# Kernel tuning notes

Measured on AMD Instinct MI355X. Metric: run time of the kernel, lower is better.

The kernel has to match this reference:

```python
"""Hybrid diffusion / flow-matching backbone over latent tokens with an un-noised context prefix.

Inputs:
  x      (BATCH, SEQ, D_MODEL)      noisy latent tokens of a flattened grid (row = t // GRID_W, col = t % GRID_W)
  c      (BATCH, D_MODEL)           conditioning vector (timestep + pooled condition)
  ctx    (BATCH, CTX_LEN, D_MODEL)  context tokens, processed by the same layer weights
  c_ctx  (D_MODEL,)                 learned constant conditioning vector for the context tokens
  plus per-layer parameters (stacked over layers of the same kind).
Output:
  (BATCH, SEQ, D_MODEL) final-RMSNorm latent stream.

Layer l: adaLN-modulated macaron pair of half-step SwiGLU FFNs around one token-mixing sub-layer.
  even l: [bidirectional chunkwise retention (RetNet) | bidirectional S5 diagonal SSM + GLU] as parallel
          head groups sharing one combined input projection and one output projection.
  odd  l: 2-D neighbourhood attention (NATTEN) with learned 2-D relative position bias, latent queries
          also attending to all context keys in the same softmax.
Context tokens only read context tokens; latent tokens read context + latent.
"""
import math
import jax, jax.numpy as jnp
from jax import lax
import numpy as np

D_MODEL = 1024
BATCH = 4
SEQ = 4096
DEPTH = 2

GRID_W = 64
CTX_LEN = 256
N_MOD = 9
D_FF = 2816
EPS = 1e-6
ROPE_BASE = 10000.0
RET_WIDTH = D_MODEL // 2
RET_HEADS = 4
RET_HEAD_DIM = RET_WIDTH // RET_HEADS
RET_CHUNK = 128
S5_WIDTH = D_MODEL - RET_WIDTH
S5_GROUP = 16
S5_GROUPS = S5_WIDTH // S5_GROUP
S5_STATE = 64
S5_DT_MIN = 0.001
S5_DT_MAX = 0.1
AB_IN_WIDTH = 4 * RET_WIDTH + S5_WIDTH
NA_HEADS = 16
NA_HEAD_DIM = D_MODEL // NA_HEADS
NA_KH_MAX = 8
NA_KW = 16
NA_QBLOCK_W = 16
NA_KSPAN_W = 2 * NA_KW
NEG_INF = -1e30


def rms_norm(x, g):
    xf = x.astype(jnp.float32)
    y = xf * lax.rsqrt(jnp.mean(xf * xf, axis=-1, keepdims=True) + EPS)
    return (y * g.astype(jnp.float32)).astype(x.dtype)


def modulate(x, g, shift, scale):
    return rms_norm(x, g) * (1 + scale) + shift


def swiglu(h, w1, w2):
    a, b = jnp.split(h @ w1, 2, axis=-1)
    return (jax.nn.silu(a) * b) @ w2


def axial_rope(x, row, col):
    dh = x.shape[-1]
    half = dh // 2
    quarter = half // 2
    inv = ROPE_BASE ** (-jnp.arange(0, half, 2, dtype=jnp.float32) / half)

    def rot(xp, pos):
        ang = pos.astype(jnp.float32)[:, None] * inv[None, :]
        cos = jnp.cos(ang)[None, :, None, :].astype(x.dtype)
        sin = jnp.sin(ang)[None, :, None, :].astype(x.dtype)
        x1, x2 = xp[..., :quarter], xp[..., quarter:]
        return jnp.concatenate([x1 * cos - x2 * sin, x2 * cos + x1 * sin], axis=-1)

    return jnp.concatenate([rot(x[..., :half], row), rot(x[..., half:], col)], axis=-1)


def retention_scan(q, k, v, log_gamma, s0):
    """Chunkwise-recurrent retention in one direction.
    q, k (B,H,L,dk), v (B,H,L,dv) float32; log_gamma (H,); s0 (B,H,dk,dv) initial state.
    Returns output (B,H,L,dv) and final state (B,H,dk,dv)."""
    B, H, L, dk = q.shape
    dv = v.shape[-1]
    C = RET_CHUNK
    N = L // C
    qc = q.reshape(B, H, N, C, dk)
    kc = k.reshape(B, H, N, C, dk)
    vc = v.reshape(B, H, N, C, dv)
    pos = jnp.arange(C, dtype=jnp.float32)
    lg = log_gamma[:, None]
    diff = pos[:, None] - pos[None, :]
    dmask = jnp.where(diff >= 0, jnp.exp(lg[:, :, None] * jnp.maximum(diff, 0.0)), 0.0)
    inner = jnp.einsum('bhnid,bhnjd->bhnij', qc, kc) * dmask[None, :, None]
    o_inner = jnp.einsum('bhnij,bhnje->bhnie', inner, vc)
    k_w = jnp.exp(lg * (C - 1 - pos))
    kv = jnp.einsum('bhnjd,bhnje->nbhde', kc * k_w[None, :, None, :, None], vc)
    chunk_decay = jnp.exp(log_gamma * C)[None, :, None, None]

    def step(s, kv_n):
        return chunk_decay * s + kv_n, s

    s_final, s_prev = lax.scan(step, s0, kv)
    q_w = jnp.exp(lg * (pos + 1.0))
    o_cross = jnp.einsum('bhnid,nbhde->bhnie', qc * q_w[None, :, None, :, None], s_prev)
    return (o_inner + o_cross).reshape(B, H, L, dv), s_final


def retention_mixer(q_l, k_l, v_l, g_l, q_c, k_c, v_c, g_c, decay_logit, row, col, need_ctx):
    """Bidirectional multi-scale retention. Latent scans start from the context final state of the same direction."""
    def heads(t):
        return t.reshape(t.shape[0], t.shape[1], RET_HEADS, RET_HEAD_DIM)

    def tr(t):
        return jnp.swapaxes(t, 1, 2).astype(jnp.float32)

    kscale = RET_HEAD_DIM ** -0.5
    ql = tr(axial_rope(heads(q_l), row, col))
    kl = tr(axial_rope(heads(k_l), row, col) * kscale)
    vl = tr(heads(v_l))
    qc = tr(heads(q_c))
    kc = tr(heads(k_c) * kscale)
    vc = tr(heads(v_c))
    log_gamma = jax.nn.log_sigmoid(decay_logit.astype(jnp.float32))
    s0 = jnp.zeros((q_l.shape[0], RET_HEADS, RET_HEAD_DIM, RET_HEAD_DIM), jnp.float32)

    def flip(t):
        return jnp.flip(t, axis=2)

    oc_f, sc_f = retention_scan(qc, kc, vc, log_gamma[0], s0)
    oc_b, sc_b = retention_scan(flip(qc), flip(kc), flip(vc), log_gamma[1], s0)
    ol_f, _ = retention_scan(ql, kl, vl, log_gamma[0], sc_f)
    ol_b, _ = retention_scan(flip(ql), flip(kl), flip(vl), log_gamma[1], sc_b)

    def finish(o, g):
        o = o * lax.rsqrt(jnp.mean(o * o, axis=-1, keepdims=True) + EPS)
        Bo, Ho, Lo, do = o.shape
        o = jnp.swapaxes(o, 1, 2).reshape(Bo, Lo, Ho * do)
        return (o * jax.nn.silu(g.astype(jnp.float32))).astype(g.dtype)

    y_l = finish(ol_f + flip(ol_b), g_l)
    y_c = finish(oc_f + flip(oc_b), g_c) if need_ctx else None
    return y_l, y_c


def _ssm_combine(e1, e2):
    a1, b1 = e1
    a2, b2 = e2
    return a1 * a2, a2 * b1 + b2


def ssm_scan(lam_bar, bu):
    a = jnp.broadcast_to(lam_bar, bu.shape)
    _, xs = lax.associative_scan(_ssm_combine, (a, bu), axis=1)
    return xs


def s5_mixer(u_lat, u_ctx, lam_re, lam_im, log_dt, b_re, b_im, c_re, c_im, d_skip, glu_w, glu_b, need_ctx):
    """Bidirectional S5: groups of 16 channels drive a 64-dim complex diagonal state (ZOH), y = Re(C x) + D u, GLU."""
    B, L, _ = u_lat.shape
    Lc = u_ctx.shape[1]
    ul = u_lat.astype(jnp.float32).reshape(B, L, S5_GROUPS, S5_GROUP)
    uc = u_ctx.astype(jnp.float32).reshape(B, Lc, S5_GROUPS, S5_GROUP)
    dsk = d_skip.astype(jnp.float32).reshape(S5_GROUPS, S5_GROUP)
    ys_l = dsk * ul
    ys_c = dsk * uc
    for direction in range(2):
        lam = lax.complex(jnp.minimum(lam_re[direction].astype(jnp.float32), -1e-4),
                          lam_im[direction].astype(jnp.float32))
        dt = jnp.exp(log_dt[direction].astype(jnp.float32))[:, None]
        lam_bar = jnp.exp(lam * dt)
        b_bar = ((lam_bar - 1.0) / lam)[..., None] * lax.complex(
            b_re[direction].astype(jnp.float32), b_im[direction].astype(jnp.float32))
        c_mat = lax.complex(c_re[direction].astype(jnp.float32), c_im[direction].astype(jnp.float32))
        if direction == 0:
            order = lambda t: t
        else:
            order = lambda t: jnp.flip(t, axis=1)
        bu_c = jnp.einsum('gpk,blgk->blgp', b_bar, order(uc).astype(jnp.complex64))
        x_c = ssm_scan(lam_bar, bu_c)
        bu_l = jnp.einsum('gpk,blgk->blgp', b_bar, order(ul).astype(jnp.complex64))
        bu_l = bu_l.at[:, 0].add(lam_bar * x_c[:, -1])
        x_l = ssm_scan(lam_bar, bu_l)
        ys_l = ys_l + order(jnp.einsum('gkp,blgp->blgk', c_mat, x_l).real)
        if need_ctx:
            ys_c = ys_c + order(jnp.einsum('gkp,blgp->blgk', c_mat, x_c).real)

    def glu(y, Ly):
        y = jax.nn.gelu(y.reshape(B, Ly, S5_WIDTH))
        y = y * jax.nn.sigmoid(y @ glu_w.astype(jnp.float32) + glu_b.astype(jnp.float32))
        return y.astype(u_lat.dtype)

    y_l = glu(ys_l, L)
    y_c = glu(ys_c, Lc) if need_ctx else None
    return y_l, y_c


def ab_mixer(h_lat, h_ctx, w_in, w_out, decay_logit, lam_re, lam_im, log_dt, b_re, b_im,
             c_re, c_im, d_skip, glu_w, glu_b, row, col, need_ctx):
    """Even layer: one combined input projection -> retention heads | S5 groups -> concat -> one output projection."""
    cuts = [RET_WIDTH, 2 * RET_WIDTH, 3 * RET_WIDTH, 4 * RET_WIDTH]
    ql, kl, vl, gl, ul = jnp.split(h_lat @ w_in, cuts, axis=-1)
    qc, kc, vc, gc, uc = jnp.split(h_ctx @ w_in, cuts, axis=-1)
    r_l, r_c = retention_mixer(ql, kl, vl, gl, qc, kc, vc, gc, decay_logit, row, col, need_ctx)
    s_l, s_c = s5_mixer(ul, uc, lam_re, lam_im, log_dt, b_re, b_im, c_re, c_im, d_skip, glu_w, glu_b, need_ctx)
    y_l = jnp.concatenate([r_l, s_l], axis=-1) @ w_out
    y_c = (jnp.concatenate([r_c, s_c], axis=-1) @ w_out) if need_ctx else None
    return y_l, y_c


def na_mixer(h_lat, h_ctx, w_qkv, w_o, rpb, need_ctx):
    """Odd layer: 2-D neighbourhood attention (min(8,ROWS) x 16 clamped window) + all context keys in one softmax."""
    B, S, _ = h_lat.shape
    rows = S // GRID_W
    kh = min(NA_KH_MAX, rows)
    H, dh = NA_HEADS, NA_HEAD_DIM
    scale = dh ** -0.5
    q, k, v = jnp.split(h_lat @ w_qkv, 3, axis=-1)
    qc, kc, vc = jnp.split(h_ctx @ w_qkv, 3, axis=-1)
    q_g = q.reshape(B, rows, GRID_W, H, dh) * scale
    k_g = k.reshape(B, rows, GRID_W, H, dh)
    v_g = v.reshape(B, rows, GRID_W, H, dh)
    k_c = kc.reshape(B, -1, H, dh)
    v_c = vc.reshape(B, -1, H, dh)
    n_cb = GRID_W // NA_QBLOCK_W
    row_start = jnp.clip(jnp.arange(rows) - kh // 2, 0, rows - kh)
    qcol = np.arange(GRID_W).reshape(n_cb, NA_QBLOCK_W)
    kcol0 = np.clip(np.arange(n_cb) * NA_QBLOCK_W - NA_KW // 2, 0, GRID_W - NA_KSPAN_W)
    kcol = kcol0[:, None] + np.arange(NA_KSPAN_W)
    wstart = np.clip(qcol - NA_KW // 2, 0, GRID_W - NA_KW)
    kc3 = kcol[:, None, :]
    col_valid = jnp.asarray((kc3 >= wstart[..., None]) & (kc3 < wstart[..., None] + NA_KW))
    col_rel = np.clip(kc3 - qcol[..., None], -(NA_KW - 1), NA_KW - 1) + NA_KW - 1
    bias_cols = rpb.astype(jnp.float32)[:, :, col_rel]
    n_loc = kh * NA_KSPAN_W

    def row_block(args):
        r, r0, q_r = args
        k_rows = lax.dynamic_slice_in_dim(k_g, r0, kh, axis=1)
        v_rows = lax.dynamic_slice_in_dim(v_g, r0, kh, axis=1)
        k_blk = k_rows[:, :, kcol]
        v_blk = v_rows[:, :, kcol]
        qb = q_r.reshape(B, n_cb, NA_QBLOCK_W, H, dh)
        s_loc = jnp.einsum('bjqhd,bijlhd->bhjqil', qb, k_blk).astype(jnp.float32)
        rel_r = r0 + jnp.arange(kh) - r + NA_KH_MAX - 1
        bias = jnp.moveaxis(bias_cols[:, rel_r], 1, 3)
        s_loc = jnp.where(col_valid[:, :, None, :], s_loc + bias, NEG_INF)
        s_ctx = jnp.einsum('bjqhd,bkhd->bhjqk', qb, k_c).astype(jnp.float32)
        s = jnp.concatenate([s_loc.reshape(B, H, n_cb, NA_QBLOCK_W, n_loc), s_ctx], axis=-1)
        p = jax.nn.softmax(s, axis=-1).astype(v_g.dtype)
        p_loc = p[..., :n_loc].reshape(B, H, n_cb, NA_QBLOCK_W, kh, NA_KSPAN_W)
        p_ctx = p[..., n_loc:]
        o = (jnp.einsum('bhjqil,bijlhd->bjqhd', p_loc, v_blk)
             + jnp.einsum('bhjqk,bkhd->bjqhd', p_ctx, v_c))
        return o.reshape(B, GRID_W, H * dh)

    o = lax.map(row_block, (jnp.arange(rows), row_start, jnp.moveaxis(q_g, 1, 0)))
    y_l = jnp.moveaxis(o, 0, 1).reshape(B, S, H * dh) @ w_o
    y_c = None
    if need_ctx:
        q_cc = qc.reshape(B, -1, H, dh) * scale
        s = jnp.einsum('bqhd,bkhd->bhqk', q_cc, k_c).astype(jnp.float32)
        p = jax.nn.softmax(s, axis=-1).astype(v_c.dtype)
        oc = jnp.einsum('bhqk,bkhd->bqhd', p, v_c)
        y_c = oc.reshape(B, -1, H * dh) @ w_o
    return y_l, y_c


def setup_inputs(seed: int = 0) -> dict:
    key = jax.random.key(seed)
    ks = jax.random.split(key, 32)
    n_even = (DEPTH + 1) // 2
    n_odd = DEPTH // 2
    nrm = jax.random.normal
    D, F = D_MODEL, D_FF
    x = nrm(ks[0], (BATCH, SEQ, D), jnp.float32)
    c = nrm(ks[1], (BATCH, D), jnp.float32)
    ctx = nrm(ks[2], (BATCH, CTX_LEN, D), jnp.float32)
    c_ctx = nrm(ks[3], (D,), jnp.float32)
    w_mod = nrm(ks[4], (DEPTH, D, N_MOD * D), jnp.float32) * (0.5 * D ** -0.5)
    b_mod = nrm(ks[5], (DEPTH, N_MOD * D), jnp.float32) * 0.02
    norm_g = 1.0 + 0.02 * nrm(ks[6], (DEPTH, 3, D), jnp.float32)
    ffn_w1 = nrm(ks[7], (DEPTH, 2, D, 2 * F), jnp.float32) * D ** -0.5
    ffn_w2 = nrm(ks[8], (DEPTH, 2, F, D), jnp.float32) * F ** -0.5
    w_in_ab = nrm(ks[9], (n_even, D, AB_IN_WIDTH), jnp.float32) * D ** -0.5
    w_out_ab = nrm(ks[10], (n_even, D, D), jnp.float32) * D ** -0.5
    base_logit = jnp.log(2.0 ** (5.0 + jnp.arange(RET_HEADS, dtype=jnp.float32)) - 1.0)
    ret_decay_logit = base_logit + 0.01 * nrm(ks[11], (n_even, 2, RET_HEADS), jnp.float32)
    gp = (n_even, 2, S5_GROUPS, S5_STATE)
    s5_lam_re = -0.5 + 0.01 * nrm(ks[12], gp, jnp.float32)
    s5_lam_im = math.pi * jnp.arange(S5_STATE, dtype=jnp.float32) + 0.01 * nrm(ks[13], gp, jnp.float32)
    s5_log_dt = jax.random.uniform(ks[14], (n_even, 2, S5_GROUPS), jnp.float32,
                                   math.log(S5_DT_MIN), math.log(S5_DT_MAX))
    bsh = (n_even, 2, S5_GROUPS, S5_STATE, S5_GROUP)
    s5_b_re = nrm(ks[15], bsh, jnp.float32) * (2 * S5_GROUP) ** -0.5
    s5_b_im = nrm(ks[16], bsh, jnp.float32) * (2 * S5_GROUP) ** -0.5
    csh = (n_even, 2, S5_GROUPS, S5_GROUP, S5_STATE)
    s5_c_re = nrm(ks[17], csh, jnp.float32) * (2 * S5_STATE) ** -0.5
    s5_c_im = nrm(ks[18], csh, jnp.float32) * (2 * S5_STATE) ** -0.5
    s5_d = nrm(ks[19], (n_even, S5_WIDTH), jnp.float32)
    s5_glu_w = nrm(ks[20], (n_even, S5_WIDTH, S5_WIDTH), jnp.float32) * S5_WIDTH ** -0.5
    s5_glu_b = 0.02 * nrm(ks[21], (n_even, S5_WIDTH), jnp.float32)
    na_w_qkv = nrm(ks[22], (n_odd, D, 3 * D), jnp.float32) * D ** -0.5
    na_w_o = nrm(ks[23], (n_odd, D, D), jnp.float32) * D ** -0.5
    na_rpb = 0.02 * nrm(ks[24], (n_odd, NA_HEADS, 2 * NA_KH_MAX - 1, 2 * NA_KW - 1), jnp.float32)
    final_g = 1.0 + 0.02 * nrm(ks[25], (D,), jnp.float32)
    return {"x": x, "c": c, "ctx": ctx, "c_ctx": c_ctx, "w_mod": w_mod, "b_mod": b_mod,
            "norm_g": norm_g, "ffn_w1": ffn_w1, "ffn_w2": ffn_w2, "w_in_ab": w_in_ab,
            "w_out_ab": w_out_ab, "ret_decay_logit": ret_decay_logit, "s5_lam_re": s5_lam_re,
            "s5_lam_im": s5_lam_im, "s5_log_dt": s5_log_dt, "s5_b_re": s5_b_re, "s5_b_im": s5_b_im,
            "s5_c_re": s5_c_re, "s5_c_im": s5_c_im, "s5_d": s5_d, "s5_glu_w": s5_glu_w,
            "s5_glu_b": s5_glu_b, "na_w_qkv": na_w_qkv, "na_w_o": na_w_o, "na_rpb": na_rpb,
            "final_g": final_g}


def reference(x, c, ctx, c_ctx, w_mod, b_mod, norm_g, ffn_w1, ffn_w2, w_in_ab, w_out_ab,
              ret_decay_logit, s5_lam_re, s5_lam_im, s5_log_dt, s5_b_re, s5_b_im, s5_c_re, s5_c_im,
              s5_d, s5_glu_w, s5_glu_b, na_w_qkv, na_w_o, na_rpb, final_g):
    S = x.shape[1]
    t = jnp.arange(S)
    row = t // GRID_W
    col = t % GRID_W
    h = x
    hc = ctx
    sc = jax.nn.silu(c)
    scc = jax.nn.silu(c_ctx)
    for layer in range(DEPTH):
        last = layer == DEPTH - 1
        i = layer // 2
        ml = jnp.split((sc @ w_mod[layer] + b_mod[layer])[:, None, :], N_MOD, axis=-1)
        mc = jnp.split((scc @ w_mod[layer] + b_mod[layer])[None, None, :], N_MOD, axis=-1)
        h = h + 0.5 * ml[2] * swiglu(modulate(h, norm_g[layer, 0], ml[0], ml[1]), ffn_w1[layer, 0], ffn_w2[layer, 0])
        hc = hc + 0.5 * mc[2] * swiglu(modulate(hc, norm_g[layer, 0], mc[0], mc[1]), ffn_w1[layer, 0], ffn_w2[layer, 0])
        a_l = modulate(h, norm_g[layer, 1], ml[3], ml[4])
        a_c = modulate(hc, norm_g[layer, 1], mc[3], mc[4])
        if layer % 2 == 0:
            y_l, y_c = ab_mixer(a_l, a_c, w_in_ab[i], w_out_ab[i], ret_decay_logit[i], s5_lam_re[i],
                                s5_lam_im[i], s5_log_dt[i], s5_b_re[i], s5_b_im[i], s5_c_re[i], s5_c_im[i],
                                s5_d[i], s5_glu_w[i], s5_glu_b[i], row, col, not last)
        else:
            y_l, y_c = na_mixer(a_l, a_c, na_w_qkv[i], na_w_o[i], na_rpb[i], not last)
        h = h + ml[5] * y_l
        h = h + 0.5 * ml[8] * swiglu(modulate(h, norm_g[layer, 2], ml[6], ml[7]), ffn_w1[layer, 1], ffn_w2[layer, 1])
        if not last:
            hc = hc + mc[5] * y_c
            hc = hc + 0.5 * mc[8] * swiglu(modulate(hc, norm_g[layer, 2], mc[6], mc[7]), ffn_w1[layer, 1], ffn_w2[layer, 1])
    return rms_norm(h, final_g)
```

## Files before the change

kernel.hip:

```cpp
#include <hip/hip_runtime.h>
#include <hip/hip_cooperative_groups.h>
#include <cstdio>
#include <cstdint>
namespace cg = cooperative_groups;

constexpr int DM = 1024, NB = 4, SEQ = 4096, CTXL = 256, FF = 2816, NMOD = 9;
constexpr int ML = NB * SEQ, MC = NB * CTXL, MT = ML + MC;
constexpr int MODW = NMOD * DM;
constexpr float EPS = 1e-6f;

namespace pg8 {
#define PG8_LAS __attribute__((address_space(3)))
typedef unsigned short bf16_t;
typedef short bf16x8 __attribute__((ext_vector_type(8)));
typedef float f32x4 __attribute__((ext_vector_type(4)));
typedef unsigned u32x4 __attribute__((ext_vector_type(4)));
constexpr int BM = 256, BK = 64, HALF = 128, HTB = HALF * BK * 2  , STAGE_BYTES = 8 * HTB, NXCD = 8, WGM = 8;

__host__ __device__ __forceinline__ int lds_byte(int r, int c) { const int st = (r >> 4) * 2 + (c >> 5), rr = r & 15, cc = c & 31, ob = rr * 64 + cc * 2; return st * 1024 + (ob ^ (((ob >> 9) & 1) << 5)); }
__host__ __device__ __forceinline__ void stage_rc(int b, int& R, int& C) { const int st = b / 1024, sb = b % 1024, swz = sb ^ (((sb >> 9) & 1) << 5); R = (st >> 1) * 16 + swz / 64; C = (st & 1) * 32 + (swz % 64) / 2; }
__host__ __device__ __forceinline__ int perm32(int rho) { const int n = rho >> 4, i = rho & 15; return 8 * (i >> 2) + 4 * n + (i & 3); }

struct Unit { int pm, pn, k0, nt, split; };
struct Gemm { const bf16_t* A; const bf16_t* Bt; int M, N, K; };

struct StaticOrder {
    int nM, nN, nwg, G, c, ntk;
    __host__ __device__ void init(int M, int N, int G_, int c_, int K_ = 0) { nM = M / BM; nN = N / BM; nwg = nM * nN; G = G_; c = c_; ntk = K_ / BK; }
    __host__ __device__ bool next(int i, Unit& u) const {
        const long L = (long)i * G + c; if (L >= nwg) return false;
        int wgid = (int)L; { const int q = nwg / NXCD, r = nwg % NXCD, xcd = wgid % NXCD, off = wgid / NXCD; wgid = (xcd < r ? xcd * (q + 1) : r * (q + 1) + (xcd - r) * q) + off; }
        const int nig = WGM * nN, gid = wgid / nig, fm = gid * WGM, gsz = (nM - fm) < WGM ? (nM - fm) : WGM;
        u.pm = fm + ((wgid % nig) % gsz); u.pn = (wgid % nig) / gsz; u.k0 = 0; u.nt = ntk; u.split = 0; return true;
    }
    __device__ __forceinline__ void a_ready(const Unit&) const {}
    __device__ __forceinline__ void done(const Unit&) const {}
};

struct SplitCtxOrder {
    StaticOrder lat; int nN, nsplit, ntp, npieces, G, c;
    __host__ __device__ void init(int MLAT, int MCTX, int N, int K, int G_, int c_, int nsplit_) { lat.init(MLAT, N, G_, c_, K); nN = N / BM; nsplit = nsplit_; ntp = (K / BK) / nsplit_; npieces = (MCTX / BM) * nN * nsplit_; G = G_; c = c_; }
    __host__ __device__ bool next(int i, Unit& u) const {
        const long L = (long)i * G + c;
        if (L < lat.nwg) return lat.next(i, u);
        const int q = (int)(L - lat.nwg); if (q >= npieces) return false;
        const int ks = q % nsplit, t = q / nsplit; u.pn = t % nN; u.pm = lat.nM + t / nN; u.k0 = ks * ntp; u.nt = ntp; u.split = 1; return true;
    }
    __device__ __forceinline__ void a_ready(const Unit&) const {}
    __device__ __forceinline__ void done(const Unit&) const {}
};

__device__ __forceinline__ unsigned cvt_pk_bf16(float lo, float hi) { unsigned r; asm volatile("v_cvt_pk_bf16_f32 %0, %1, %2" : "=v"(r) : "v"(lo), "v"(hi)); return r; }
__device__ __forceinline__ float bf_lo(unsigned w) { return __uint_as_float(w << 16); }
__device__ __forceinline__ float bf_hi(unsigned w) { return __uint_as_float(w & 0xffff0000u); }
__device__ __forceinline__ float fsilu(float a) { return a * __builtin_amdgcn_rcpf(1.0f + __expf(-a)); }
__device__ __forceinline__ float fsigmoid(float a) { return __builtin_amdgcn_rcpf(1.0f + __expf(-a)); }

struct EpiSwiglu {
    static constexpr bool PERM = true, AFTER_DRAIN = false;
    bf16_t* O; int ldo;
    __device__ __forceinline__ void operator()(const f32x4 (&acc)[2][2][4][2], const Unit& u, int wr, int wc, int fr, int fq) const {
        const int row0 = u.pm * BM + wr * 64 + fr, col0 = u.pn * HALF + wc * 32 + 8 * fq;
#pragma unroll
        for (int ai = 0; ai < 2; ++ai)
#pragma unroll
            for (int m = 0; m < 4; ++m) {
                bf16_t* rowp = O + (size_t)(row0 + ai * HALF + m * 16) * ldo + col0;
                float h[8];
#pragma unroll
                for (int n = 0; n < 2; ++n)
#pragma unroll
                    for (int i = 0; i < 4; ++i) { const float a = acc[ai][0][m][n][i], b = acc[ai][1][m][n][i]; h[4 * n + i] = fsilu(a) * b; }
                u32x4 w; w.x = cvt_pk_bf16(h[0], h[1]); w.y = cvt_pk_bf16(h[2], h[3]); w.z = cvt_pk_bf16(h[4], h[5]); w.w = cvt_pk_bf16(h[6], h[7]);
                *(u32x4*)rowp = w;
            }
    }
};

struct EpiResid {
    static constexpr bool PERM = false, AFTER_DRAIN = false;
    const float* rin_lat; const float* rin_ctx; float* rout_lat; float* rout_ctx; const float* gate; float* part; float gs;
    __device__ __forceinline__ void operator()(const f32x4 (&acc)[2][2][4][2], const Unit& u, int wr, int wc, int fr, int fq) const {
        const bool lat = u.pm < (ML / BM);
        const int bidx = lat ? (u.pm >> 4) : 4;
        const float* gp = gate + (size_t)bidx * MODW;
        const float* ri = lat ? rin_lat + (size_t)u.pm * BM * DM : rin_ctx + (size_t)(u.pm - ML / BM) * BM * DM;
        float* ro = lat ? rout_lat + (size_t)u.pm * BM * DM : rout_ctx + (size_t)(u.pm - ML / BM) * BM * DM;
        const int col0 = u.pn * BM + wc * 32 + 4 * fq;
        f32x4 gv[2][2];
#pragma unroll
        for (int bj = 0; bj < 2; ++bj)
#pragma unroll
            for (int n = 0; n < 2; ++n) gv[bj][n] = *(const f32x4*)(gp + col0 + bj * HALF + n * 16) * gs;
#pragma unroll
        for (int ai = 0; ai < 2; ++ai)
#pragma unroll
            for (int m = 0; m < 4; ++m) {
                const size_t off = (size_t)(ai * HALF + wr * 64 + m * 16 + fr) * DM + col0;
#pragma unroll
                for (int bj = 0; bj < 2; ++bj)
#pragma unroll
                    for (int n = 0; n < 2; ++n) {
                        if (u.split) { float* o = part + ((size_t)(u.k0 / u.nt) * MC + (size_t)(u.pm - ML / BM) * BM) * DM + off + bj * HALF + n * 16; *(f32x4*)o = gv[bj][n] * acc[ai][bj][m][n]; }
                        else { const f32x4 r = *(const f32x4*)(ri + off + bj * HALF + n * 16); *(f32x4*)(ro + off + bj * HALF + n * 16) = r + gv[bj][n] * acc[ai][bj][m][n]; } }
            }
    }
};

struct EpiWin {
    static constexpr bool PERM = true, AFTER_DRAIN = false;
    bf16_t* QKVG; bf16_t* U; const float* rope;
    __device__ __forceinline__ void operator()(const f32x4 (&acc)[2][2][4][2], const Unit& u, int wr, int wc, int fr, int fq) const {
        const int row0 = u.pm * BM + wr * 64 + fr;
        if (u.pn >= 4) {
            bf16_t* base = u.pn < 8 ? QKVG + u.pn * BM : U + (u.pn - 8) * BM; const int ld = u.pn < 8 ? 2048 : 512;
            const int col0 = wc * 32 + 8 * fq;
#pragma unroll
            for (int ai = 0; ai < 2; ++ai)
#pragma unroll
                for (int m = 0; m < 4; ++m) { bf16_t* rowp = base + (size_t)(row0 + ai * HALF + m * 16) * ld + col0;
#pragma unroll
                    for (int bj = 0; bj < 2; ++bj) { const f32x4 v0 = acc[ai][bj][m][0], v1 = acc[ai][bj][m][1];
                        u32x4 w; w.x = cvt_pk_bf16(v0[0], v0[1]); w.y = cvt_pk_bf16(v0[2], v0[3]); w.z = cvt_pk_bf16(v1[0], v1[1]); w.w = cvt_pk_bf16(v1[2], v1[3]);
                        *(u32x4*)(rowp + bj * HALF) = w; } }
        } else {
            const bool lat = u.pm < (ML / BM);
            const float sc = u.pn >= 2 ? 0.08838834764831845f : 1.0f;
            const int hh = wc >> 1, rot = wc & 1, f0 = 8 * fq;
            const int dcol = u.pn * BM + 128 * hh + 64 * rot + f0;
#pragma unroll
            for (int ai = 0; ai < 2; ++ai)
#pragma unroll
                for (int m = 0; m < 4; ++m) {
                    const int row = row0 + ai * HALF + m * 16;
                    float y1[8], y2[8];
                    const int t = row & (SEQ - 1), pos = rot ? (t & 63) : (t >> 6);
                    const float* rp = rope + (size_t)(pos * 32 + f0) * 2;
#pragma unroll
                    for (int n = 0; n < 2; ++n) {
                        f32x4 cs0 = (f32x4){1.f, 0.f, 1.f, 0.f}, cs1 = cs0;
                        if (lat) { cs0 = *(const f32x4*)(rp + 8 * n); cs1 = *(const f32x4*)(rp + 8 * n + 4); }
                        const f32x4 x1 = acc[ai][0][m][n], x2 = acc[ai][1][m][n];
                        y1[4 * n + 0] = (x1[0] * cs0[0] - x2[0] * cs0[1]) * sc; y2[4 * n + 0] = (x2[0] * cs0[0] + x1[0] * cs0[1]) * sc;
                        y1[4 * n + 1] = (x1[1] * cs0[2] - x2[1] * cs0[3]) * sc; y2[4 * n + 1] = (x2[1] * cs0[2] + x1[1] * cs0[3]) * sc;
                        y1[4 * n + 2] = (x1[2] * cs1[0] - x2[2] * cs1[1]) * sc; y2[4 * n + 2] = (x2[2] * cs1[0] + x1[2] * cs1[1]) * sc;
                        y1[4 * n + 3] = (x1[3] * cs1[2] - x2[3] * cs1[3]) * sc; y2[4 * n + 3] = (x2[3] * cs1[2] + x1[3] * cs1[3]) * sc;
                    }
                    bf16_t* rowp = QKVG + (size_t)row * 2048 + dcol;
                    u32x4 w; w.x = cvt_pk_bf16(y1[0], y1[1]); w.y = cvt_pk_bf16(y1[2], y1[3]); w.z = cvt_pk_bf16(y1[4], y1[5]); w.w = cvt_pk_bf16(y1[6], y1[7]);
                    *(u32x4*)rowp = w;
                    w.x = cvt_pk_bf16(y2[0], y2[1]); w.y = cvt_pk_bf16(y2[2], y2[3]); w.z = cvt_pk_bf16(y2[4], y2[5]); w.w = cvt_pk_bf16(y2[6], y2[7]);
                    *(u32x4*)(rowp + 32) = w;
                }
        }
    }
};

struct EpiGlu {
    static constexpr bool PERM = true, AFTER_DRAIN = false;
    const bf16_t* YS; bf16_t* YM; const float* bias;
    __device__ __forceinline__ void operator()(const f32x4 (&acc)[2][2][4][2], const Unit& u, int wr, int wc, int fr, int fq) const {
        const int row0 = u.pm * BM + wr * 64 + fr, col0 = u.pn * BM + wc * 32 + 8 * fq;
        f32x4 bv[2][2];
#pragma unroll
        for (int bj = 0; bj < 2; ++bj)
#pragma unroll
            for (int n = 0; n < 2; ++n) bv[bj][n] = *(const f32x4*)(bias + col0 + bj * HALF + 4 * n);
#pragma unroll
        for (int ai = 0; ai < 2; ++ai)
#pragma unroll
            for (int m = 0; m < 4; ++m) { const int row = row0 + ai * HALF + m * 16;
#pragma unroll
                for (int bj = 0; bj < 2; ++bj) {
                    const u32x4 yv = *(const u32x4*)(YS + (size_t)row * 512 + col0 + bj * HALF);
                    const f32x4 z0 = acc[ai][bj][m][0] + bv[bj][0], z1 = acc[ai][bj][m][1] + bv[bj][1];
                    u32x4 w;
                    w.x = cvt_pk_bf16(bf_lo(yv.x) * fsigmoid(z0[0]), bf_hi(yv.x) * fsigmoid(z0[1]));
                    w.y = cvt_pk_bf16(bf_lo(yv.y) * fsigmoid(z0[2]), bf_hi(yv.y) * fsigmoid(z0[3]));
                    w.z = cvt_pk_bf16(bf_lo(yv.z) * fsigmoid(z1[0]), bf_hi(yv.z) * fsigmoid(z1[1]));
                    w.w = cvt_pk_bf16(bf_lo(yv.w) * fsigmoid(z1[2]), bf_hi(yv.w) * fsigmoid(z1[3]));
                    *(u32x4*)(YM + (size_t)row * DM + 512 + col0 + bj * HALF) = w; } }
    }
};

struct EpiBf16S {
    static constexpr bool PERM = true, AFTER_DRAIN = false;
    bf16_t* O; int ldo; int nscale; float scale0;
    __device__ __forceinline__ void operator()(const f32x4 (&acc)[2][2][4][2], const Unit& u, int wr, int wc, int fr, int fq) const {
        const int row0 = u.pm * BM + wr * 64 + fr, col0 = u.pn * BM + wc * 32 + 8 * fq;
        const float sc = u.pn < nscale ? scale0 : 1.0f;
#pragma unroll
        for (int ai = 0; ai < 2; ++ai)
#pragma unroll
            for (int m = 0; m < 4; ++m) { bf16_t* rowp = O + (size_t)(row0 + ai * HALF + m * 16) * ldo + col0;
#pragma unroll
                for (int bj = 0; bj < 2; ++bj) { const f32x4 v0 = acc[ai][bj][m][0] * sc, v1 = acc[ai][bj][m][1] * sc;
                    u32x4 w; w.x = cvt_pk_bf16(v0[0], v0[1]); w.y = cvt_pk_bf16(v0[2], v0[3]); w.z = cvt_pk_bf16(v1[0], v1[1]); w.w = cvt_pk_bf16(v1[2], v1[3]);
                    *(u32x4*)(rowp + bj * HALF) = w; } }
    }
};
template <class Epi, class Sched, bool ALIGN_EPI = false, bool SP2 = false>
__device__ __forceinline__ void gemm_phase(PG8_LAS unsigned char* lds, const Gemm g, const Sched& S, const Epi& E) {
    int tid_ = threadIdx.x; asm volatile("" : "+v"(tid_));
    const int tid = tid_, wid = __builtin_amdgcn_readfirstlane(tid >> 6), lane = tid & 63, wr = wid >> 2, wc = wid & 3, fr = lane & 15, fq = lane >> 4;
    const int K = g.K;
    unsigned voffA[2], voffB[2];
#pragma unroll
    for (int i = 0; i < 2; ++i) { int R, C; stage_rc(tid * 16 + i * 8192, R, C); const int Rb = Epi::PERM ? ((R & ~31) + perm32(R & 31)) : R;
        voffA[i] = (unsigned)(R * K + C) * 2u; voffB[i] = (unsigned)(Rb * K + C) * 2u; }
    const size_t kstep = (size_t)(BK * 2);
    const size_t hstep = (size_t)HALF * K * 2;
    const size_t tstep = 2 * hstep;
    const unsigned ldsw = (unsigned)wid * 1024u;
    const int aoff = lds_byte(wr * 64 + fr, fq * 8), boff = lds_byte(wc * 32 + fr, fq * 8);
#define PG8_SA(b, h) (((b) * 2 + (h)) * HTB)
#define PG8_SB(b, h) ((4 + (b) * 2 + (h)) * HTB)
#define PG8_STAGE(bufoff, gbase, voff) do { _Pragma("unroll") for (int _i = 0; _i < 2; ++_i) \
        __builtin_amdgcn_global_load_lds((const unsigned*)((const char*)(gbase) + (voff)[_i]), (PG8_LAS unsigned*)(lds + (bufoff) + ldsw + _i * 8192), 16, 0, 0); } while (0)
#define PG8_LDA(dst, b, h) do { _Pragma("unroll") for (int m = 0; m < 4; ++m) _Pragma("unroll") for (int k = 0; k < 2; ++k) dst[m][k] = *(const PG8_LAS bf16x8*)(lds + PG8_SA(b, h) + aoff + m * 2048 + k * 1024); } while (0)
#define PG8_LDB(dst, b, h) do { _Pragma("unroll") for (int n = 0; n < 2; ++n) _Pragma("unroll") for (int k = 0; k < 2; ++k) dst[n][k] = *(const PG8_LAS bf16x8*)(lds + PG8_SB(b, h) + boff + n * 2048 + k * 1024); } while (0)
#define PG8_MMA(ai, bj, At, Bt) do { __builtin_amdgcn_s_setprio(1); _Pragma("unroll") for (int m = 0; m < 4; ++m) _Pragma("unroll") for (int n = 0; n < 2; ++n) _Pragma("unroll") for (int k = 0; k < 2; ++k) \
        acc[ai][bj][m][n] = __builtin_amdgcn_mfma_f32_16x16x32_bf16(Bt[n][k], At[m][k], acc[ai][bj][m][n], 0, 0, 0); __builtin_amdgcn_s_setprio(0); } while (0)
#define PG8_WAIT_V(n) asm volatile("s_waitcnt vmcnt(" #n ")" ::: "memory")
#define PG8_WAIT_L(n) asm volatile("s_waitcnt lgkmcnt(" #n ")" ::: "memory")
#define PG8_BAR __builtin_amdgcn_s_barrier()
#define PG8_SCHED __builtin_amdgcn_sched_barrier(0)
    Unit cur, nxt; int ui = 0;
    if (!S.next(0, cur)) return;
    f32x4 acc[2][2][4][2];
#pragma unroll
    for (int a = 0; a < 2; ++a)
#pragma unroll
        for (int b = 0; b < 2; ++b)
#pragma unroll
            for (int m = 0; m < 4; ++m)
#pragma unroll
                for (int n = 0; n < 2; ++n) acc[a][b][m][n] = (f32x4){0.f, 0.f, 0.f, 0.f};
    bf16x8 At[4][2], B0[2][2], B1[2][2];
    const char* cA = (const char*)g.A + (size_t)cur.pm * tstep + (size_t)cur.k0 * kstep; const char* cB = (const char*)g.Bt + (size_t)cur.pn * tstep + (size_t)cur.k0 * kstep;
    S.a_ready(cur);
    if constexpr (SP2) {
        PG8_STAGE(PG8_SB(0, 0), cB, voffB); PG8_STAGE(PG8_SB(0, 1), cB + hstep, voffB); PG8_STAGE(PG8_SA(0, 0), cA, voffA); PG8_STAGE(PG8_SA(0, 1), cA + hstep, voffA);
        if (wr == 1) PG8_BAR;
        PG8_WAIT_V(2); PG8_BAR;
        PG8_STAGE(PG8_SB(1, 0), cB + kstep, voffB); PG8_STAGE(PG8_SA(1, 0), cA + kstep, voffA); PG8_STAGE(PG8_SB(1, 1), cB + hstep + kstep, voffB);
        PG8_WAIT_V(6); PG8_BAR;
    } else {
        PG8_STAGE(PG8_SB(0, 0), cB, voffB); PG8_STAGE(PG8_SA(0, 0), cA, voffA); PG8_STAGE(PG8_SB(0, 1), cB + hstep, voffB); PG8_STAGE(PG8_SA(0, 1), cA + hstep, voffA);
        if (wr == 1) PG8_BAR;
        PG8_WAIT_V(4); PG8_BAR;
        PG8_STAGE(PG8_SB(1, 0), cB + kstep, voffB); PG8_STAGE(PG8_SA(1, 0), cA + kstep, voffA); PG8_STAGE(PG8_SB(1, 1), cB + hstep + kstep, voffB);
        PG8_WAIT_V(6); PG8_BAR;
    }
    for (;;) {
        const bool has_next = S.next(ui + 1, nxt);
        const char* nA = has_next ? (const char*)g.A + (size_t)nxt.pm * tstep + (size_t)nxt.k0 * kstep : cA; const char* nB = has_next ? (const char*)g.Bt + (size_t)nxt.pn * tstep + (size_t)nxt.k0 * kstep : cB;
        const int nt = cur.nt;
        for (int t = 0; t < nt; t += 2) {
            const bool last = (t == nt - 2);
            const char* a1 = cA + (size_t)(t + 1) * kstep;
            const char* a2 = last ? nA : cA + (size_t)(t + 2) * kstep; const char* b2 = last ? nB : cB + (size_t)(t + 2) * kstep;
            const char* a3 = a2 + kstep; const char* b3 = b2 + kstep;
            if (last && has_next) S.a_ready(nxt);
            if constexpr (SP2) {
            PG8_LDB(B0, 0, 0); PG8_LDB(B1, 0, 1); PG8_SCHED; PG8_LDA(At, 0, 0); PG8_STAGE(PG8_SA(1, 1), a1 + hstep, voffA);
            PG8_WAIT_V(8); PG8_WAIT_L(0); PG8_BAR; PG8_MMA(0, 0, At, B0); PG8_MMA(0, 1, At, B1); PG8_BAR; PG8_SCHED;
            PG8_LDA(At, 0, 1); PG8_STAGE(PG8_SB(0, 0), b2, voffB); PG8_STAGE(PG8_SB(0, 1), b2 + hstep, voffB); PG8_STAGE(PG8_SA(0, 0), a2, voffA);
            PG8_WAIT_V(8); PG8_WAIT_L(0); PG8_BAR; PG8_MMA(1, 0, At, B0); PG8_MMA(1, 1, At, B1); PG8_BAR; PG8_SCHED;
            PG8_LDB(B0, 1, 0); PG8_LDB(B1, 1, 1); PG8_SCHED; PG8_LDA(At, 1, 0); PG8_STAGE(PG8_SA(0, 1), a2 + hstep, voffA);
            PG8_WAIT_V(8); PG8_WAIT_L(0); PG8_BAR; PG8_MMA(0, 0, At, B0); PG8_MMA(0, 1, At, B1); PG8_BAR; PG8_SCHED;
            PG8_LDA(At, 1, 1); PG8_STAGE(PG8_SB(1, 0), b3, voffB); PG8_STAGE(PG8_SB(1, 1), b3 + hstep, voffB); PG8_STAGE(PG8_SA(1, 0), a3, voffA);
            PG8_WAIT_V(8); PG8_WAIT_L(0); PG8_BAR; PG8_MMA(1, 0, At, B0); PG8_MMA(1, 1, At, B1); PG8_BAR; PG8_SCHED;
            } else {
            PG8_LDB(B0, 0, 0); PG8_SCHED; PG8_LDA(At, 0, 0); PG8_STAGE(PG8_SA(1, 1), a1 + hstep, voffA);
            PG8_WAIT_L(8); PG8_BAR; PG8_WAIT_L(0); PG8_MMA(0, 0, At, B0); PG8_BAR; PG8_SCHED;
            PG8_LDB(B1, 0, 1); PG8_STAGE(PG8_SB(0, 0), b2, voffB);
            PG8_BAR; PG8_WAIT_L(0); PG8_MMA(0, 1, At, B1); PG8_BAR;
            PG8_LDA(At, 0, 1); PG8_STAGE(PG8_SA(0, 0), a2, voffA);
            PG8_BAR; PG8_WAIT_L(0); PG8_MMA(1, 0, At, B0); PG8_BAR; PG8_SCHED;
            PG8_STAGE(PG8_SB(0, 1), b2 + hstep, voffB);
            PG8_WAIT_V(6); PG8_BAR; PG8_MMA(1, 1, At, B1); PG8_BAR;
            PG8_LDB(B0, 1, 0); PG8_SCHED; PG8_LDA(At, 1, 0); PG8_STAGE(PG8_SA(0, 1), a2 + hstep, voffA);
            PG8_WAIT_L(8); PG8_BAR; PG8_WAIT_L(0); PG8_MMA(0, 0, At, B0); PG8_BAR; PG8_SCHED;
            PG8_LDB(B1, 1, 1); PG8_STAGE(PG8_SB(1, 0), b3, voffB);
            PG8_BAR; PG8_WAIT_L(0); PG8_MMA(0, 1, At, B1); PG8_BAR;
            PG8_LDA(At, 1, 1); PG8_STAGE(PG8_SA(1, 0), a3, voffA);
            PG8_BAR; PG8_WAIT_L(0); PG8_MMA(1, 0, At, B0); PG8_BAR; PG8_SCHED;
            PG8_STAGE(PG8_SB(1, 1), b3 + hstep, voffB);
            PG8_WAIT_V(6); PG8_BAR; PG8_MMA(1, 1, At, B1); PG8_BAR;
            }
        }
        if constexpr (ALIGN_EPI) { if (wr == 0) PG8_BAR; }
        if constexpr (!Epi::AFTER_DRAIN) { E(acc, cur, wr, wc, fr, fq); S.done(cur); }
        if (!has_next) break;
#pragma unroll
        for (int a = 0; a < 2; ++a)
#pragma unroll
            for (int b = 0; b < 2; ++b)
#pragma unroll
                for (int m = 0; m < 4; ++m)
#pragma unroll
                    for (int n = 0; n < 2; ++n) acc[a][b][m][n] = (f32x4){0.f, 0.f, 0.f, 0.f};
        cur = nxt; cA = nA; cB = nB; ++ui;
        if constexpr (ALIGN_EPI) { if (wr == 1) PG8_BAR; }
    }
    PG8_WAIT_V(0);
    if constexpr (!ALIGN_EPI) { if (wr == 0) PG8_BAR; }
    PG8_BAR;
    if constexpr (Epi::AFTER_DRAIN) { E.fused(acc, cur, wr, wc, fr, fq, lds, wid, lane); S.done(cur); }
#undef PG8_SA
#undef PG8_SB
#undef PG8_STAGE
#undef PG8_LDA
#undef PG8_LDB
#undef PG8_MMA
#undef PG8_WAIT_V
#undef PG8_WAIT_L
#undef PG8_BAR
#undef PG8_SCHED
}
}

#define LAS __attribute__((address_space(3)))
typedef unsigned short bf16;
typedef unsigned v4u __attribute__((ext_vector_type(4)));
typedef unsigned v2u __attribute__((ext_vector_type(2)));
typedef float f32x4 __attribute__((ext_vector_type(4)));
typedef float f32x2 __attribute__((ext_vector_type(2)));
typedef short bf16x8 __attribute__((ext_vector_type(8)));
typedef short s16x4 __attribute__((ext_vector_type(4)));

constexpr size_t MiB = 1u << 20;
constexpr size_t WS_MOD   = 1 * MiB;
constexpr size_t WS_ROPE  = WS_MOD + 512 * 1024;
constexpr size_t WS_LB    = WS_ROPE + 64 * 1024;
constexpr size_t WS_LBT   = WS_LB + 64 * 1024;
constexpr size_t WS_BBR   = WS_LBT + 64 * 1024;
constexpr size_t WS_BBI   = WS_BBR + 256 * 1024;
constexpr size_t WS_CM    = WS_BBI + 256 * 1024;
static_assert(WS_CM + 256 * 1024 <= 4 * MiB, "param block");
constexpr size_t WS_W1    = 4 * MiB;
constexpr size_t WS_W2    = 48 * MiB;
constexpr size_t WS_WIN   = 70 * MiB;
constexpr size_t WS_WOUT  = 75 * MiB;
constexpr size_t WS_GLU   = 77 * MiB;
constexpr size_t WS_WQKV  = 78 * MiB;
constexpr size_t WS_WO    = 84 * MiB;
constexpr size_t WS_HCTX  = 86 * MiB;
constexpr size_t WS_XN    = 90 * MiB;
constexpr size_t WS_R     = 124 * MiB;
constexpr size_t WS_HID   = WS_R;
constexpr size_t WS_QKVG  = WS_R;
constexpr size_t WS_U     = WS_R + 68 * MiB;
constexpr size_t WS_KVS   = WS_R + 85 * MiB;
constexpr size_t WS_SF    = WS_R + 119 * MiB;
constexpr size_t WS_YS    = WS_R + 128 * MiB;
constexpr size_t WS_QK    = WS_R;
constexpr size_t WS_VT    = WS_R + 68 * MiB;
constexpr size_t WS_PARTF = WS_R + 96 * MiB;
constexpr size_t WS_PARTM = WS_R;
constexpr size_t WS_END   = WS_R + 145 * MiB;

constexpr size_t WS_BAR = 0;
constexpr int BARLDS_OFF = 147456 - 64;
constexpr int NWAVES = 8, NTHREADS = 512;
constexpr int LDS_BYTES = 147456;

struct Args {
    const float* in[26]; float* out; unsigned char* ws; int probe; int pad;
};
typedef const __attribute__((address_space(4))) Args* KArgs;
__device__ __forceinline__ KArgs kargs() { KArgs p = (KArgs)__builtin_amdgcn_kernarg_segment_ptr(); asm volatile("" : "+s"(p)); return p; }
enum { I_X = 0, I_C, I_CTX, I_CCTX, I_WMOD, I_BMOD, I_NORMG, I_W1, I_W2, I_WIN, I_WOUT, I_DECAY, I_LAMRE, I_LAMIM, I_LOGDT, I_BRE, I_BIM, I_CRE, I_CIM,
       I_S5D, I_GLUW, I_GLUB, I_WQKV, I_WO, I_RPB, I_FINALG };

__device__ __forceinline__ unsigned f2bf(float f) { unsigned u = __builtin_bit_cast(unsigned, f); return (u + 0x7fffu + ((u >> 16) & 1u)) >> 16; }
__device__ __forceinline__ unsigned pk2(float lo, float hi) { return f2bf(lo) | (f2bf(hi) << 16); }
__device__ __forceinline__ float bf2f(unsigned short h) { return __uint_as_float((unsigned)h << 16); }
__device__ __forceinline__ float blo(unsigned w) { return __uint_as_float(w << 16); }
__device__ __forceinline__ float bhi(unsigned w) { return __uint_as_float(w & 0xffff0000u); }
__device__ __forceinline__ int opaque_tid() { int t = threadIdx.x; asm volatile("" : "+v"(t)); return t; }
__device__ __forceinline__ float wave_sum(float v) {
#pragma unroll
    for (int o = 1; o < 64; o <<= 1) v += __shfl_xor(v, o);
    return v;
}
__device__ __forceinline__ void sincos_acc(float x, float& s, float& c) {
    const float k = rintf(x * 0.6366197723675814f);
    float r = fmaf(k, -1.5703125f, x); r = fmaf(k, -4.837512969970703125e-4f, r); r = fmaf(k, -7.54978995489188216e-8f, r);
    const float r2 = r * r;
    float sp = 2.7557319e-6f; sp = fmaf(sp, r2, -1.9841270e-4f); sp = fmaf(sp, r2, 8.3333333e-3f); sp = fmaf(sp, r2, -1.6666667e-1f); sp = fmaf(sp * r2, r, r);
    float cp = -2.7557319e-7f; cp = fmaf(cp, r2, 2.4801587e-5f); cp = fmaf(cp, r2, -1.3888889e-3f); cp = fmaf(cp, r2, 4.1666667e-2f); cp = fmaf(cp, r2, -0.5f); cp = fmaf(cp, r2, 1.0f);
    const int q = ((int)k) & 3;
    s = (q == 0) ? sp : (q == 1) ? cp : (q == 2) ? -sp : -cp;
    c = (q == 0) ? cp : (q == 1) ? -sp : (q == 2) ? -cp : sp;
}
__device__ __forceinline__ float gelu_tanh(float v) {
    const float t = 0.7978845608028654f * (v + 0.044715f * v * v * v);
    const float e = __expf(2.0f * t);
    const float th = 1.0f - 2.0f * __builtin_amdgcn_rcpf(e + 1.0f);
    return 0.5f * v * (1.0f + th);
}

__device__ __forceinline__ int map_row(int kind, int n) {
    if (kind == 1) { const int j = n < FF ? n : n - FF; return 256 * (j >> 7) + (n < FF ? 0 : 128) + (j & 127); }
    if (kind == 2 && n < 1024) { const int tile = n >> 8, hh = (n >> 7) & 1, d = n & 127; return 256 * tile + 128 * ((d >> 5) & 1) + 64 * hh + 32 * (d >> 6) + (d & 31); }
    return n;
}
__device__ __forceinline__ void p0_transpose_item(const float* W, int K, int N, int kind, bf16* WT, LAS float* scr, int item, int lane) {
    const int nblk = N / 32, kb = item / nblk, nb = item % nblk, k0 = 64 * kb, n0 = 32 * nb;
    const int drow = map_row(kind, n0);
#pragma unroll 8
    for (int i = 0; i < 32; ++i) { const int kk = 2 * i + (lane >> 5); scr[kk * 33 + (lane & 31)] = W[(size_t)(k0 + kk) * N + n0 + (lane & 31)]; }
    asm volatile("s_waitcnt lgkmcnt(0)" ::: "memory");
    const int c = lane & 7;
#pragma unroll
    for (int j = 0; j < 4; ++j) { const int n = (lane >> 3) + 8 * j; const LAS float* s = scr + (8 * c) * 33 + n;
        v4u o; o.x = pk2(s[0 * 33], s[1 * 33]); o.y = pk2(s[2 * 33], s[3 * 33]); o.z = pk2(s[4 * 33], s[5 * 33]); o.w = pk2(s[6 * 33], s[7 * 33]);
        *(v4u*)(WT + (size_t)(drow + n) * K + k0 + 8 * c) = o; }
    asm volatile("s_waitcnt lgkmcnt(0)" ::: "memory");
}

struct WDesc { const float* W; bf16* dst; int K, N, kind, items; };
__device__ __forceinline__ WDesc wdesc(KArgs a, int mi) {
    WDesc d;
    if (mi < 4)       { d.W = a->in[I_W1] + (size_t)mi * DM * 2 * FF; d.dst = (bf16*)(a->ws + WS_W1) + (size_t)mi * 2 * FF * DM; d.K = DM; d.N = 2 * FF; d.kind = 1; }
    else if (mi < 8)  { d.W = a->in[I_W2] + (size_t)(mi - 4) * FF * DM; d.dst = (bf16*)(a->ws + WS_W2) + (size_t)(mi - 4) * DM * FF; d.K = FF; d.N = DM; d.kind = 0; }
    else if (mi == 8) { d.W = a->in[I_WIN]; d.dst = (bf16*)(a->ws + WS_WIN); d.K = DM; d.N = 2560; d.kind = 2; }
    else if (mi == 9) { d.W = a->in[I_WOUT]; d.dst = (bf16*)(a->ws + WS_WOUT); d.K = DM; d.N = DM; d.kind = 0; }
    else if (mi == 10){ d.W = a->in[I_GLUW]; d.dst = (bf16*)(a->ws + WS_GLU); d.K = 512; d.N = 512; d.kind = 0; }
    else if (mi == 11){ d.W = a->in[I_WQKV]; d.dst = (bf16*)(a->ws + WS_WQKV); d.K = DM; d.N = 3072; d.kind = 0; }
    else              { d.W = a->in[I_WO]; d.dst = (bf16*)(a->ws + WS_WO); d.K = DM; d.N = DM; d.kind = 0; }
    d.items = (d.K / 64) * (d.N / 32);
    return d;
}
constexpr int NWMAT = 13;

__device__ __forceinline__ void p0_prologue(KArgs a, LAS unsigned char* lds, int G) {
    const int tid = opaque_tid(), lane = tid & 63, wave = __builtin_amdgcn_readfirstlane(tid >> 6);
    {
        LAS float* sv = (LAS float*)lds;
        LAS float* red = (LAS float*)(lds + 32768);
        bool have = false;
        for (int it = blockIdx.x; it < 2 * (MODW / 64); it += G) {
            if (!have) {
                for (int i = tid; i < 5 * DM; i += NTHREADS) { const int b = i >> 10, k = i & 1023; const float v = b < 4 ? a->in[I_C][b * DM + k] : a->in[I_CCTX][k]; sv[k * 8 + b] = v / (1.0f + expf(-v)); }
                __syncthreads(); have = true;
            }
            const int layer = it / (MODW / 64), n = (it % (MODW / 64)) * 64 + lane;
            const float* wp = a->in[I_WMOD] + (size_t)layer * DM * MODW + n;
            float acc[5] = {0.f, 0.f, 0.f, 0.f, 0.f};
#pragma unroll 8
            for (int kk = 0; kk < 128; ++kk) { const int k = wave * 128 + kk; const float w = wp[(size_t)k * MODW];
                const f32x4 s0 = *(const LAS f32x4*)(sv + k * 8); const float s4 = sv[k * 8 + 4];
                acc[0] = fmaf(s0[0], w, acc[0]); acc[1] = fmaf(s0[1], w, acc[1]); acc[2] = fmaf(s0[2], w, acc[2]); acc[3] = fmaf(s0[3], w, acc[3]); acc[4] = fmaf(s4, w, acc[4]); }
#pragma unroll
            for (int b = 0; b < 5; ++b) red[(wave * 5 + b) * 64 + lane] = acc[b];
            __syncthreads();
            if (tid < 320) { const int b = tid >> 6, l = tid & 63, nn = (it % (MODW / 64)) * 64 + l; float s = a->in[I_BMOD][layer * MODW + nn];
#pragma unroll
                for (int w = 0; w < 8; ++w) s += red[(w * 5 + b) * 64 + l];
                ((float*)(a->ws + WS_MOD))[((size_t)layer * 5 + b) * MODW + nn] = s; }
            __syncthreads();
        }
        __syncthreads();
    }
    const int gtid = blockIdx.x * NTHREADS + tid, GT = G * NTHREADS;
    for (int i = gtid; i < MC * DM / 4; i += GT) ((f32x4*)(a->ws + WS_HCTX))[i] = ((const f32x4*)a->in[I_CTX])[i];
    for (int i = gtid; i < 64 * 32; i += GT) { const int pos = i >> 5, f = i & 31; const float inv = exp2f(-(float)f * (13.287712379549449f / 32.0f));
        float s, c; sincos_acc((float)pos * inv, s, c); ((f32x2*)(a->ws + WS_ROPE))[i] = (f32x2){c, s}; }
    for (int i = gtid; i < 2 * 32 * 64; i += GT) {
        const int p = i & 63, dg = i >> 6;
        const float lr = fminf(a->in[I_LAMRE][i], -1e-4f), li = a->in[I_LAMIM][i], dt = expf(a->in[I_LOGDT][dg]);
        float s, c; sincos_acc(li * dt, s, c); const float mg = expf(lr * dt); const float br = mg * c, bi = mg * s;
        ((f32x2*)(a->ws + WS_LB))[i] = (f32x2){br, bi};
        float s64, c64; sincos_acc(li * dt * 64.0f, s64, c64); const float m64 = expf(lr * dt * 64.0f);
        ((f32x2*)(a->ws + WS_LBT))[i] = (f32x2){m64 * c64, m64 * s64};
        const float nr = br - 1.0f, ni = bi, den = 1.0f / (lr * lr + li * li);
        const float cr = (nr * lr + ni * li) * den, ci = (ni * lr - nr * li) * den;
        for (int k = 0; k < 16; ++k) {
            const float bre = a->in[I_BRE][(size_t)i * 16 + k], bim = a->in[I_BIM][(size_t)i * 16 + k];
            ((float*)(a->ws + WS_BBR))[((size_t)dg * 16 + k) * 64 + p] = cr * bre - ci * bim;
            ((float*)(a->ws + WS_BBI))[((size_t)dg * 16 + k) * 64 + p] = cr * bim + ci * bre;
            const float cre = a->in[I_CRE][((size_t)dg * 16 + k) * 64 + p], cim = a->in[I_CIM][((size_t)dg * 16 + k) * 64 + p];
            ((unsigned*)(a->ws + WS_CM))[((size_t)dg * 16 + k) * 64 + p] = pk2(cre, -cim);
        }
    }
    {
        LAS float* scr = (LAS float*)(lds + wave * 16384);
        const int gw = blockIdx.x * NWAVES + wave, NGW = G * NWAVES;
        int total = 0;
        for (int mi = 0; mi < NWMAT; ++mi) total += wdesc(a, mi).items;
        for (int it = gw; it < total; it += NGW) {
            int r = it;
            for (int mi = 0; mi < NWMAT; ++mi) { const WDesc d = wdesc(a, mi); if (r < d.items) { p0_transpose_item(d.W, d.K, d.N, d.kind, d.dst, scr, r, lane); break; } r -= d.items; }
        }
    }
}

__device__ __forceinline__ void norm_phase(const float* src_lat, const float* src_ctx, bf16* XN, const float* g, const float* mod  , int ishift, int nrows, int G, const float* part = nullptr, int npart = 0, float* hctx_rw = nullptr) {
    const int tid = opaque_tid(), lane = tid & 63, wave = __builtin_amdgcn_readfirstlane(tid >> 6);
    const int gw = blockIdx.x * NWAVES + wave, NGW = G * NWAVES;
    f32x4 gv[4];
#pragma unroll
    for (int j = 0; j < 4; ++j) gv[j] = *((const f32x4*)g + lane + 64 * j);
    for (int row = gw; row < nrows; row += NGW) {
        const float* xr = row < ML ? src_lat + (size_t)row * DM : src_ctx + (size_t)(row - ML) * DM;
        const int bidx = row < ML ? (row >> 12) : 4;
        const float* sh = mod + (size_t)bidx * MODW + ishift * DM; const float* sc = sh + DM;
        f32x4 v[4]; float s = 0.f;
#pragma unroll
        for (int j = 0; j < 4; ++j) v[j] = *((const f32x4*)xr + lane + 64 * j);
        if (npart > 0 && row >= ML) {
            for (int pp = 0; pp < npart; ++pp) { const float* pr = part + ((size_t)pp * MC + (row - ML)) * DM;
#pragma unroll
                for (int j = 0; j < 4; ++j) v[j] += *((const f32x4*)pr + lane + 64 * j); }
#pragma unroll
            for (int j = 0; j < 4; ++j) *((f32x4*)(hctx_rw + (size_t)(row - ML) * DM) + lane + 64 * j) = v[j];
        }
#pragma unroll
        for (int j = 0; j < 4; ++j) s += (v[j][0] * v[j][0] + v[j][1] * v[j][1]) + (v[j][2] * v[j][2] + v[j][3] * v[j][3]);
        const float rstd = rsqrtf(wave_sum(s) * (1.0f / DM) + EPS);
#pragma unroll
        for (int j = 0; j < 4; ++j) {
            const f32x4 shv = *((const f32x4*)sh + lane + 64 * j), scv = *((const f32x4*)sc + lane + 64 * j);
            const f32x4 y = v[j] * rstd * gv[j] * (scv + 1.0f) + shv;
            *((v2u*)(XN + (size_t)row * DM) + lane + 64 * j) = (v2u){pk2(y[0], y[1]), pk2(y[2], y[3])};
        }
    }
}
__device__ __forceinline__ void final_norm_phase(float* io, const float* g, int G) {
    const int tid = opaque_tid(), lane = tid & 63, wave = __builtin_amdgcn_readfirstlane(tid >> 6);
    const int gw = blockIdx.x * NWAVES + wave, NGW = G * NWAVES;
    f32x4 gv[4];
#pragma unroll
    for (int j = 0; j < 4; ++j) gv[j] = *((const f32x4*)g + lane + 64 * j);
    for (int row = gw; row < ML; row += NGW) {
        float* xr = io + (size_t)row * DM;
        f32x4 v[4]; float s = 0.f;
#pragma unroll
        for (int j = 0; j < 4; ++j) { v[j] = *((const f32x4*)xr + lane + 64 * j); s += (v[j][0] * v[j][0] + v[j][1] * v[j][1]) + (v[j][2] * v[j][2] + v[j][3] * v[j][3]); }
        const float rstd = rsqrtf(wave_sum(s) * (1.0f / DM) + EPS);
#pragma unroll
        for (int j = 0; j < 4; ++j) *((f32x4*)xr + lane + 64 * j) = v[j] * rstd * gv[j];
    }
}

#define XB_TMO      128
#define XB_XCNT(j)  (256  + 64 * (j))
#define XB_XSUB(j)  (1280 + 64 * (j))
#define XB_XGEN(j)  (2304 + 64 * (j))
#define XB_TOP      3328
#define XB_TOPGEN   3392
#define XCD_BAR_WORDS 3456
#define XB_SPIN_CAP (1u << 18)

__device__ __forceinline__ unsigned xb_ld(unsigned* p)              { return __hip_atomic_load(p, __ATOMIC_RELAXED, __HIP_MEMORY_SCOPE_AGENT); }
__device__ __forceinline__ unsigned xb_add(unsigned* p, unsigned v) { return __hip_atomic_fetch_add(p, v, __ATOMIC_RELAXED, __HIP_MEMORY_SCOPE_AGENT); }
__device__ __forceinline__ unsigned xb_xcc_id() { return (unsigned)__builtin_amdgcn_s_getreg((3 << 11) | 20) & 0xFu; }
#define XB_SPIN(cond, bar) do { unsigned _sp = 0; while (cond) { __builtin_amdgcn_s_sleep(1); \
    if ((++_sp & 255u) == 0u) { if (xb_ld(&(bar)[XB_TMO])) break; if (_sp > XB_SPIN_CAP) { atomicAdd(&(bar)[XB_TMO], 1u); break; } } } } while (0)

struct XcdBarrier {
    unsigned* bar; unsigned x;
    volatile LAS unsigned* st;
};

__device__ __forceinline__ XcdBarrier xcd_barrier_post(unsigned* bar, volatile LAS unsigned* st) {
    XcdBarrier b; b.bar = bar; b.x = xb_xcc_id(); b.st = st;
    if (threadIdx.x == 0) (void)xb_add(&bar[XB_XCNT(b.x)], 1u);
    return b;
}
__device__ __forceinline__ void xcd_barrier_complete(unsigned* bar, unsigned x, unsigned& nloc, unsigned& nx) {
    const unsigned G = gridDim.x * gridDim.y * gridDim.z;
    unsigned sum, cnt, mine, sp = 0u;
    for (;;) {
        sum = 0u; cnt = 0u; mine = 0u;
#pragma unroll
        for (unsigned j = 0; j < 16; ++j) { const unsigned c = xb_ld(&bar[XB_XCNT(j)]); sum += c; cnt += (c > 0u) ? 1u : 0u; mine = (j == x) ? c : mine; }
        if (sum == G) break;
        __builtin_amdgcn_s_sleep(1);
        if ((++sp & 255u) == 0u) { if (xb_ld(&bar[XB_TMO])) break; if (sp > XB_SPIN_CAP) { atomicAdd(&bar[XB_TMO], 1u); break; } }
    }
    nloc = mine > 0u ? mine : 1u; nx = cnt > 0u ? cnt : 1u;
}

__device__ __forceinline__ void xcd_barrier(const XcdBarrier& b) {
    asm volatile("s_waitcnt vmcnt(0)" ::: "memory");
    __syncthreads();
    if (threadIdx.x == 0) {
        unsigned* bar = b.bar; unsigned bx = b.x; asm volatile("" : "+s"(bar), "+s"(bx));
        __builtin_amdgcn_s_waitcnt(0);
        unsigned nloc = b.st[0], nx = b.st[1];
        const unsigned old = xb_add(&bar[XB_XSUB(bx)], 1u);
        const unsigned gen = old / nloc;
        if (old + 1u == (gen + 1u) * nloc) {
            __builtin_amdgcn_fence(__ATOMIC_RELEASE, "agent");
            asm volatile("s_waitcnt vmcnt(0)" ::: "memory");
            const unsigned og = xb_add(&bar[XB_TOP], 1u);
            const unsigned tg = og / nx;
            if (og + 1u == (tg + 1u) * nx) xb_add(&bar[XB_TOPGEN], 1u);
            else XB_SPIN(xb_ld(&bar[XB_TOPGEN]) == tg, bar);
            __builtin_amdgcn_fence(__ATOMIC_ACQUIRE, "agent");
            xb_add(&bar[XB_XGEN(bx)], 1u);
            asm volatile("s_waitcnt vmcnt(0)" ::: "memory");
        } else {
            XB_SPIN(xb_ld(&bar[XB_XGEN(bx)]) == gen, bar);
            __builtin_amdgcn_fence(__ATOMIC_ACQUIRE, "agent");
            asm volatile("s_waitcnt vmcnt(0)" ::: "memory");
        }
    }
    __syncthreads();
}


__device__ __forceinline__ void xcd_barrier_census(const XcdBarrier& b) {
    if (threadIdx.x == 0) { unsigned nloc, nx; xcd_barrier_complete(b.bar, b.x, nloc, nx); b.st[0] = nloc; b.st[1] = nx; }
    __syncthreads();
}

typedef float f32x4m __attribute__((ext_vector_type(4)));
#define MFMA16(a, b, c) __builtin_amdgcn_mfma_f32_16x16x32_bf16((a), (b), (c), 0, 0, 0)
__device__ __forceinline__ unsigned off_b(unsigned row, unsigned ch) { return 256u * row + 16u * (ch ^ (((row & 3u) << 2) | ((row >> 2) & 3u))); }
__device__ __forceinline__ bf16x8 tr_frag(LAS unsigned char* tile, int lane, int c, int ks) {
    const unsigned g = lane >> 4, q = (lane & 15) >> 2, p = lane & 3;
    const s16x4 lo = __builtin_amdgcn_ds_read_tr16_b64_v4i16((LAS s16x4*)(tile + off_b(32 * ks + 8 * g + q, 2 * c + (p >> 1)) + 8 * (p & 1)));
    const s16x4 hi = __builtin_amdgcn_ds_read_tr16_b64_v4i16((LAS s16x4*)(tile + off_b(32 * ks + 8 * g + 4 + q, 2 * c + (p >> 1)) + 8 * (p & 1)));
    return (bf16x8){lo[0], lo[1], lo[2], lo[3], hi[0], hi[1], hi[2], hi[3]};
}
__device__ __forceinline__ bf16x8 pack8(const f32x4 a, const f32x4 b) {
    v4u w; w.x = pk2(a[0], a[1]); w.y = pk2(a[2], a[3]); w.z = pk2(b[0], b[1]); w.w = pk2(b[2], b[3]);
    return __builtin_bit_cast(bf16x8, w);
}
__device__ __forceinline__ float log_sigmoid(float x) { return -log1pf(expf(-x)); }

__device__ __forceinline__ int ret_row0(int b, int s) { return s < 2 ? ML + b * CTXL + s * 128 : b * SEQ + (s - 2) * 128; }

__device__ __forceinline__ void r1_unit(KArgs a, LAS unsigned char* lds, int unit) {
    const int tid = opaque_tid(), lane = tid & 63, wave = __builtin_amdgcn_readfirstlane(tid >> 6);
    const int s = unit % 34, bh = unit / 34, h = bh & 3, b = bh >> 2, row0 = ret_row0(b, s);
    const bf16* QKVG = (const bf16*)(a->ws + WS_QKVG);
    const float lgf = log_sigmoid(a->in[I_DECAY][h]), lgb = log_sigmoid(a->in[I_DECAY][4 + h]);
#pragma unroll
    for (int it = 0; it < 4; ++it) {
        const int n = tid + NTHREADS * it, row = n >> 4, ch = n & 15;
        const bf16* kp = QKVG + (size_t)(row0 + row) * 2048 + 512 + 128 * h + 8 * ch;
        const v4u kv = *(const v4u*)kp, vv = *(const v4u*)(kp + 512);
        const float wf = expf(lgf * (float)(127 - row)), wb = expf(lgb * (float)row);
        v4u kf, kb;
        kf.x = pk2(blo(kv.x) * wf, bhi(kv.x) * wf); kf.y = pk2(blo(kv.y) * wf, bhi(kv.y) * wf); kf.z = pk2(blo(kv.z) * wf, bhi(kv.z) * wf); kf.w = pk2(blo(kv.w) * wf, bhi(kv.w) * wf);
        kb.x = pk2(blo(kv.x) * wb, bhi(kv.x) * wb); kb.y = pk2(blo(kv.y) * wb, bhi(kv.y) * wb); kb.z = pk2(blo(kv.z) * wb, bhi(kv.z) * wb); kb.w = pk2(blo(kv.w) * wb, bhi(kv.w) * wb);
        const unsigned o = off_b(row, ch);
        *(LAS v4u*)(lds + o) = kf; *(LAS v4u*)(lds + 32768 + o) = kb; *(LAS v4u*)(lds + 65536 + o) = vv;
    }
    __syncthreads();
    f32x4 accf[8], accb[8];
#pragma unroll
    for (int c = 0; c < 8; ++c) { accf[c] = (f32x4){0.f, 0.f, 0.f, 0.f}; accb[c] = (f32x4){0.f, 0.f, 0.f, 0.f}; }
#pragma unroll
    for (int ks = 0; ks < 4; ++ks) {
        const bf16x8 kf = tr_frag(lds, lane, wave, ks), kb = tr_frag(lds + 32768, lane, wave, ks);
#pragma unroll
        for (int c = 0; c < 8; ++c) { const bf16x8 vf = tr_frag(lds + 65536, lane, c, ks); accf[c] = MFMA16(kf, vf, accf[c]); accb[c] = MFMA16(kb, vf, accb[c]); }
    }
    bf16* Sf = (bf16*)(a->ws + WS_KVS) + ((size_t)(bh * 2 + 0) * 34 + s) * 16384;
    bf16* Sb = (bf16*)(a->ws + WS_KVS) + ((size_t)(bh * 2 + 1) * 34 + s) * 16384;
    const int d0 = 16 * wave + 4 * (lane >> 4);
#pragma unroll
    for (int c = 0; c < 8; ++c) { const int e = 16 * c + (lane & 15);
        *(v2u*)(Sf + e * 128 + d0) = (v2u){pk2(accf[c][0], accf[c][1]), pk2(accf[c][2], accf[c][3])};
        *(v2u*)(Sb + e * 128 + d0) = (v2u){pk2(accb[c][0], accb[c][1]), pk2(accb[c][2], accb[c][3])}; }
    __syncthreads();
}

__device__ __forceinline__ void r2_items(KArgs a, int G) {
    const int gtid = blockIdx.x * NTHREADS + opaque_tid(), GT = G * NTHREADS;
    for (int idx = gtid; idx < 32 * 4096; idx += GT) {
        const int bhd = idx >> 12, o4 = idx & 4095, dir = bhd & 1, h = (bhd >> 1) & 3;
        const float decay = expf(log_sigmoid(a->in[I_DECAY][dir * 4 + h]) * 128.0f);
        bf16* base = (bf16*)(a->ws + WS_KVS) + (size_t)bhd * 34 * 16384 + o4 * 4;
        const long step = dir == 0 ? 16384 : -16384;
        bf16* p0 = base + (dir == 0 ? 0 : 16384); bf16* p2 = base + (dir == 0 ? 2 * 16384 : 33 * 16384);
        v2u v[34];
        { bf16* p = p0;
#pragma unroll
          for (int i = 0; i < 34; ++i) { if (i == 2) p = p2; v[i] = *(const v2u*)p; p += step; asm volatile("" : "+v"(p)); } }
        float st0 = 0.f, st1 = 0.f, st2 = 0.f, st3 = 0.f;
        { bf16* p = p0;
#pragma unroll
          for (int i = 0; i < 34; ++i) { if (i == 2) p = p2;
            *(v2u*)p = (v2u){pk2(st0, st1), pk2(st2, st3)}; p += step; asm volatile("" : "+v"(p));
            st0 = fmaf(decay, st0, blo(v[i].x)); st1 = fmaf(decay, st1, bhi(v[i].x)); st2 = fmaf(decay, st2, blo(v[i].y)); st3 = fmaf(decay, st3, bhi(v[i].y)); } }
    }
}

__device__ __forceinline__ void r3_unit(KArgs a, LAS unsigned char* lds, int unit) {
    const int tid = opaque_tid(), lane = tid & 63, wave = __builtin_amdgcn_readfirstlane(tid >> 6);
    const int s = unit % 34, bh = unit / 34, h = bh & 3, b = bh >> 2, row0 = ret_row0(b, s);
    const bf16* QKVG = (const bf16*)(a->ws + WS_QKVG);
    const float l2f = log_sigmoid(a->in[I_DECAY][h]) * 1.4426950408889634f, l2b = log_sigmoid(a->in[I_DECAY][4 + h]) * 1.4426950408889634f;
#pragma unroll
    for (int it = 0; it < 4; ++it) {
        const int n = tid + NTHREADS * it, row = n >> 4, ch = n & 15;
        *(LAS v4u*)(lds + off_b(row, ch)) = *(const v4u*)(QKVG + (size_t)(row0 + row) * 2048 + 1024 + 128 * h + 8 * ch);
    }
    __syncthreads();
    const int fr = lane & 15, g = lane >> 4;
    bf16x8 qf[4];
#pragma unroll
    for (int ks = 0; ks < 4; ++ks) qf[ks] = *(const bf16x8*)(QKVG + (size_t)(row0 + 16 * wave + fr) * 2048 + 128 * h + 32 * ks + 8 * g);
    f32x4 acco[8];
#pragma unroll
    for (int c = 0; c < 8; ++c) acco[c] = (f32x4){0.f, 0.f, 0.f, 0.f};
    const int iq = 16 * wave + fr;
#pragma unroll
    for (int jt = 0; jt < 4; ++jt) {
        f32x4 sa = (f32x4){0.f, 0.f, 0.f, 0.f}, sb = sa;
        const int ja = 32 * jt + 8 * (fr >> 2) + (fr & 3);
        const bf16* kpa = QKVG + (size_t)(row0 + ja) * 2048 + 512 + 128 * h + 8 * g;
#pragma unroll
        for (int ks = 0; ks < 4; ++ks) {
            const bf16x8 ka = *(const bf16x8*)(kpa + 32 * ks), kb = *(const bf16x8*)(kpa + 4 * 2048 + 32 * ks);
            sa = MFMA16(ka, qf[ks], sa); sb = MFMA16(kb, qf[ks], sb);
        }
        f32x4 pa, pb;
#pragma unroll
        for (int r = 0; r < 4; ++r) {
            const int j0 = 32 * jt + 8 * g + r, d0 = iq - j0, d1 = d0 - 4;
            const float w0 = (d0 >= 0 ? __builtin_amdgcn_exp2f(l2f * (float)d0) : 0.f) + (d0 <= 0 ? __builtin_amdgcn_exp2f(-l2b * (float)d0) : 0.f);
            const float w1 = (d1 >= 0 ? __builtin_amdgcn_exp2f(l2f * (float)d1) : 0.f) + (d1 <= 0 ? __builtin_amdgcn_exp2f(-l2b * (float)d1) : 0.f);
            pa[r] = sa[r] * w0; pb[r] = sb[r] * w1;
        }
        const bf16x8 pf = pack8(pa, pb);
#pragma unroll
        for (int c = 0; c < 8; ++c) { const bf16x8 vf = tr_frag(lds, lane, c, jt); acco[c] = MFMA16(pf, vf, acco[c]); }
    }
    const bf16* Sf = (const bf16*)(a->ws + WS_KVS) + ((size_t)(bh * 2 + 0) * 34 + s) * 16384;
    const bf16* Sb = (const bf16*)(a->ws + WS_KVS) + ((size_t)(bh * 2 + 1) * 34 + s) * 16384;
    float ff[4], fb[4];
#pragma unroll
    for (int r = 0; r < 4; ++r) { const int i = 16 * wave + 4 * g + r; ff[r] = __builtin_amdgcn_exp2f(l2f * (float)(i + 1)); fb[r] = __builtin_amdgcn_exp2f(l2b * (float)(128 - i)); }
    float ss[4] = {0.f, 0.f, 0.f, 0.f};
#pragma unroll
    for (int c = 0; c < 8; ++c) {
        f32x4 t1 = (f32x4){0.f, 0.f, 0.f, 0.f}, t2 = t1;
        const int e = 16 * c + fr;
#pragma unroll
        for (int ks = 0; ks < 4; ++ks) {
            const bf16x8 s1 = *(const bf16x8*)(Sf + e * 128 + 32 * ks + 8 * g), s2 = *(const bf16x8*)(Sb + e * 128 + 32 * ks + 8 * g);
            t1 = MFMA16(qf[ks], s1, t1); t2 = MFMA16(qf[ks], s2, t2);
        }
#pragma unroll
        for (int r = 0; r < 4; ++r) { const float o = acco[c][r] + ff[r] * t1[r] + fb[r] * t2[r]; acco[c][r] = o; ss[r] = fmaf(o, o, ss[r]); }
    }
#pragma unroll
    for (int r = 0; r < 4; ++r) { float v = ss[r]; v += __shfl_xor(v, 1); v += __shfl_xor(v, 2); v += __shfl_xor(v, 4); v += __shfl_xor(v, 8); ss[r] = rsqrtf(v * (1.0f / 128.0f) + EPS); }
    bf16* YM = (bf16*)(a->ws + WS_XN);
#pragma unroll
    for (int r = 0; r < 4; ++r) { const size_t row = (size_t)(row0 + 16 * wave + 4 * g + r);
#pragma unroll
        for (int c = 0; c < 8; ++c) { const int e = 16 * c + fr; const float gt = bf2f(QKVG[row * 2048 + 1536 + 128 * h + e]);
            YM[row * DM + 128 * h + e] = (bf16)f2bf(acco[c][r] * ss[r] * (gt * __builtin_amdgcn_rcpf(1.0f + __expf(-gt)))); } }
    __syncthreads();
}

__device__ __forceinline__ int s5_row0(int b, int c) { return c < 4 ? ML + b * CTXL + 64 * c : b * SEQ + 64 * (c - 4); }
constexpr int S5_WLDS = 12288;

__device__ __forceinline__ void s5_stage_u(KArgs a, LAS float* us, int rowbase, int g, int lane) {
    const bf16* up = (const bf16*)(a->ws + WS_U) + (size_t)(rowbase + lane) * 512 + 16 * g;
    const v4u u0 = *(const v4u*)up, u1 = *(const v4u*)(up + 8);
    LAS f32x4* d = (LAS f32x4*)(us + lane * 16);
    d[0] = (f32x4){blo(u0.x), bhi(u0.x), blo(u0.y), bhi(u0.y)}; d[1] = (f32x4){blo(u0.z), bhi(u0.z), blo(u0.w), bhi(u0.w)};
    d[2] = (f32x4){blo(u1.x), bhi(u1.x), blo(u1.y), bhi(u1.y)}; d[3] = (f32x4){blo(u1.z), bhi(u1.z), blo(u1.w), bhi(u1.w)};
    asm volatile("s_waitcnt lgkmcnt(0)" ::: "memory");
}
#define S5_STEP(t_)  { const LAS f32x4* up_ = (const LAS f32x4*)(us + (t_) * 16); const f32x4 ua = up_[0], ub = up_[1], uc = up_[2], ud = up_[3]; \
        float br_ = bbr[0] * ua[0], bi_ = bbi[0] * ua[0]; \
        br_ = fmaf(bbr[1], ua[1], br_); bi_ = fmaf(bbi[1], ua[1], bi_); br_ = fmaf(bbr[2], ua[2], br_); bi_ = fmaf(bbi[2], ua[2], bi_); br_ = fmaf(bbr[3], ua[3], br_); bi_ = fmaf(bbi[3], ua[3], bi_); \
        br_ = fmaf(bbr[4], ub[0], br_); bi_ = fmaf(bbi[4], ub[0], bi_); br_ = fmaf(bbr[5], ub[1], br_); bi_ = fmaf(bbi[5], ub[1], bi_); br_ = fmaf(bbr[6], ub[2], br_); bi_ = fmaf(bbi[6], ub[2], bi_); br_ = fmaf(bbr[7], ub[3], br_); bi_ = fmaf(bbi[7], ub[3], bi_); \
        br_ = fmaf(bbr[8], uc[0], br_); bi_ = fmaf(bbi[8], uc[0], bi_); br_ = fmaf(bbr[9], uc[1], br_); bi_ = fmaf(bbi[9], uc[1], bi_); br_ = fmaf(bbr[10], uc[2], br_); bi_ = fmaf(bbi[10], uc[2], bi_); br_ = fmaf(bbr[11], uc[3], br_); bi_ = fmaf(bbi[11], uc[3], bi_); \
        br_ = fmaf(bbr[12], ud[0], br_); bi_ = fmaf(bbi[12], ud[0], bi_); br_ = fmaf(bbr[13], ud[1], br_); bi_ = fmaf(bbi[13], ud[1], bi_); br_ = fmaf(bbr[14], ud[2], br_); bi_ = fmaf(bbi[14], ud[2], bi_); br_ = fmaf(bbr[15], ud[3], br_); bi_ = fmaf(bbi[15], ud[3], bi_); \
        const float nr_ = fmaf(lr, xr, fmaf(-li, xi, br_)), ni_ = fmaf(lr, xi, fmaf(li, xr, bi_)); xr = nr_; xi = ni_; }

__device__ __forceinline__ void s1_unit(KArgs a, LAS unsigned char* wl, int wu, int lane) {
    const int c = wu % 68, bgd = wu / 68, dir = bgd & 1, g = (bgd >> 1) & 31, b = bgd >> 6, dg = dir * 32 + g, p = lane;
    LAS float* us = (LAS float*)wl;
    s5_stage_u(a, us, s5_row0(b, c), g, lane);
    const f32x2 lb = ((const f32x2*)(a->ws + WS_LB))[dg * 64 + p]; const float lr = lb.x, li = lb.y;
    float bbr[16], bbi[16];
#pragma unroll
    for (int k = 0; k < 16; ++k) { bbr[k] = ((const float*)(a->ws + WS_BBR))[(dg * 16 + k) * 64 + p]; bbi[k] = ((const float*)(a->ws + WS_BBI))[(dg * 16 + k) * 64 + p]; }
    float xr = 0.f, xi = 0.f;
    if (dir == 0) { for (int t = 0; t < 64; ++t) S5_STEP(t) }
    else { for (int t = 63; t >= 0; --t) S5_STEP(t) }
    ((f32x2*)(a->ws + WS_SF))[(size_t)wu * 64 + p] = (f32x2){xr, xi};
    asm volatile("s_waitcnt lgkmcnt(0)" ::: "memory");
}
__device__ __forceinline__ void s2_items(KArgs a, int G) {
    const int gtid = blockIdx.x * NTHREADS + opaque_tid(), GT = G * NTHREADS;
    for (int idx = gtid; idx < 4 * 32 * 2 * 64; idx += GT) {
        const int p = idx & 63, bgd = idx >> 6, dir = bgd & 1, g = (bgd >> 1) & 31, dg = dir * 32 + g;
        const f32x2 lt = ((const f32x2*)(a->ws + WS_LBT))[dg * 64 + p];
        f32x2* base = (f32x2*)(a->ws + WS_SF) + (size_t)bgd * 68 * 64 + p;
        const long step = dir == 0 ? 64 : -64;
        f32x2* q0 = base + (dir == 0 ? 0 : 3 * 64); f32x2* q4 = base + (dir == 0 ? 4 * 64 : 67 * 64);
        float cr = 0.f, ci = 0.f;
        f32x2* pl = q0; f32x2* ps = q0;
#pragma unroll
        for (int hb = 0; hb < 2; ++hb) {
            f32x2 v[34];
#pragma unroll
            for (int j = 0; j < 34; ++j) { if (34 * hb + j == 4) pl = q4; v[j] = *pl; pl += step; asm volatile("" : "+v"(pl)); }
#pragma unroll
            for (int j = 0; j < 34; ++j) { if (34 * hb + j == 4) ps = q4; *ps = (f32x2){cr, ci}; ps += step; asm volatile("" : "+v"(ps));
                const float nr = fmaf(lt.x, cr, fmaf(-lt.y, ci, v[j].x)), ni = fmaf(lt.x, ci, fmaf(lt.y, cr, v[j].y)); cr = nr; ci = ni; }
        }
    }
}
__device__ __forceinline__ void s3_unit(KArgs a, LAS unsigned char* wl, int wu, int lane) {
    const int c = wu % 68, bg = wu / 68, g = bg & 31, b = bg >> 5, p = lane, fr = lane & 15, gq = lane >> 4;
    LAS float* us = (LAS float*)wl; LAS unsigned char* xs = wl + 4096;
    const int rowbase = s5_row0(b, c);
    s5_stage_u(a, us, rowbase, g, lane);
    f32x4 acc[4];
#pragma unroll
    for (int i = 0; i < 4; ++i) acc[i] = (f32x4){0.f, 0.f, 0.f, 0.f};
#pragma unroll
    for (int dir = 0; dir < 2; ++dir) {
        const int dg = dir * 32 + g;
        const f32x2 lb = ((const f32x2*)(a->ws + WS_LB))[dg * 64 + p]; const float lr = lb.x, li = lb.y;
        float bbr[16], bbi[16];
#pragma unroll
        for (int k = 0; k < 16; ++k) { bbr[k] = ((const float*)(a->ws + WS_BBR))[(dg * 16 + k) * 64 + p]; bbi[k] = ((const float*)(a->ws + WS_BBI))[(dg * 16 + k) * 64 + p]; }
        bf16x8 cm[4];
#pragma unroll
        for (int ks = 0; ks < 4; ++ks) cm[ks] = *(const bf16x8*)((const bf16*)(a->ws + WS_CM) + (size_t)(dg * 16 + fr) * 128 + 32 * ks + 8 * gq);
        const f32x2 x0 = ((const f32x2*)(a->ws + WS_SF))[((size_t)((b * 32 + g) * 2 + dir) * 68 + c) * 64 + p];
        float xr = x0.x, xi = x0.y;
#pragma unroll
        for (int half = 0; half < 2; ++half) {
            const int hs = dir ? 1 - half : half;
            for (int tt = 0; tt < 32; ++tt) {
                const int tl = dir ? 31 - tt : tt, t = 32 * hs + tl;
                S5_STEP(t)
                *(LAS unsigned*)(xs + tl * 256 + (((p >> 2) ^ (tl & 15)) * 16) + (p & 3) * 4) = pk2(xr, xi);
            }
            asm volatile("s_waitcnt lgkmcnt(0)" ::: "memory");
#pragma unroll
            for (int th = 0; th < 2; ++th) {
                const int row = 16 * th + fr;
                f32x4 d = acc[2 * hs + th];
#pragma unroll
                for (int ks = 0; ks < 4; ++ks) { const bf16x8 xf = *(const LAS bf16x8*)(xs + row * 256 + (((4 * ks + gq) ^ (row & 15)) * 16)); d = MFMA16(cm[ks], xf, d); }
                acc[2 * hs + th] = d;
            }
            asm volatile("s_waitcnt lgkmcnt(0)" ::: "memory");
        }
    }
    const f32x4 dsk = *(const f32x4*)(a->in[I_S5D] + 16 * g + 4 * gq);
    bf16* YS = (bf16*)(a->ws + WS_YS);
#pragma unroll
    for (int T4 = 0; T4 < 4; ++T4) {
        const int t = 16 * T4 + fr; const f32x4 u4 = *(const LAS f32x4*)(us + t * 16 + 4 * gq);
        const f32x4 y = acc[T4] + dsk * u4;
        *(v2u*)(YS + (size_t)(rowbase + t) * 512 + 16 * g + 4 * gq) = (v2u){pk2(gelu_tanh(y[0]), gelu_tanh(y[1])), pk2(gelu_tanh(y[2]), gelu_tanh(y[3]))};
    }
    asm volatile("s_waitcnt lgkmcnt(0)" ::: "memory");
}

constexpr int NA_KSTR = 144, NA_VSTR = 976, NA_VCSTR = 528;
constexpr int NA_VOFF = 480 * NA_KSTR;
constexpr int NA_VCOFF = 256 * NA_KSTR;
__device__ __forceinline__ void na_unit(KArgs a, LAS unsigned char* lds, int unit) {
    const int tid = opaque_tid(), lane = tid & 63, wave = __builtin_amdgcn_readfirstlane(tid >> 6);
    const int rb = unit & 7, cb = (unit >> 3) & 3, h = (unit >> 5) & 15, b = unit >> 9, fr = lane & 15, g = lane >> 4;
    const bf16* QK = (const bf16*)(a->ws + WS_QK); const bf16* VT = (const bf16*)(a->ws + WS_VT); bf16* AO = (bf16*)(a->ws + WS_XN);
    const int kcol0 = min(max(16 * cb - 8, 0), 32);
    const int Rlo = min(max(8 * rb - 4, 0), 56), nrows = min(max(8 * rb + 3, 0), 56) + 8 - Rlo;
    const int r = 8 * rb + wave, r0 = min(max(r - 4, 0), 56);
    {
        const bf16* kg = QK + (size_t)(b * SEQ + Rlo * 64 + kcol0) * 2048 + 1024 + 64 * h;
        { v4u t[8]; const int lim = nrows * 256;
#pragma unroll
          for (int it = 0; it < 8; ++it) { const int n = tid + NTHREADS * it, key = n >> 3, ch = n & 7, kr = key >> 5, co = key & 31; if (n < lim) t[it] = *(const v4u*)(kg + (size_t)(kr * 64 + co) * 2048 + 8 * ch); }
#pragma unroll
          for (int it = 0; it < 8; ++it) { const int n = tid + NTHREADS * it, key = n >> 3, ch = n & 7; if (n < lim) *(LAS v4u*)(lds + key * NA_KSTR + ch * 16) = t[it]; } }
        const bf16* vg = VT + (size_t)(64 * h) * MT + b * SEQ + Rlo * 64 + kcol0;
        { v4u t[8];
#pragma unroll
          for (int it = 0; it < 8; ++it) { const int n = tid + NTHREADS * it, d = n / 60, rem = n - d * 60, kr = rem >> 2, c4 = rem & 3; if (n < 64 * 60 && kr < nrows) t[it] = *(const v4u*)(vg + (size_t)d * MT + kr * 64 + 8 * c4); }
#pragma unroll
          for (int it = 0; it < 8; ++it) { const int n = tid + NTHREADS * it, d = n / 60, rem = n - d * 60, kr = rem >> 2, c4 = rem & 3; if (n < 64 * 60 && kr < nrows) *(LAS v4u*)(lds + NA_VOFF + d * NA_VSTR + (kr * 32 + 8 * c4) * 2) = t[it]; } }
    }
    const int tq0 = b * SEQ + r * 64 + 16 * cb;
    const bf16* qb = QK + (size_t)tq0 * 2048 + 64 * h;
    const unsigned qoff = (unsigned)(fr * 2048 + 8 * g);
    bf16x8 qf[2]; qf[0] = *(const bf16x8*)(qb + qoff); qf[1] = *(const bf16x8*)(qb + qoff + 32);
    const int koffl = (8 * (fr >> 2) + (fr & 3)) * NA_KSTR + 16 * g;
    const int cq = 16 * cb + fr, ws = min(max(cq - 8, 0), 48);
    const int vbase = kcol0 + 8 * g - ws, ibase = kcol0 + 8 * g - cq + 15;
    const float* rpb = a->in[I_RPB] + (size_t)h * 15 * 31;
    f32x4 o[4];
#pragma unroll
    for (int dt = 0; dt < 4; ++dt) o[dt] = (f32x4){0.f, 0.f, 0.f, 0.f};
    float mrun = -1e30f, lsum = 0.f;
    __syncthreads();
#pragma unroll
    for (int half = 0; half < 2; ++half) {
        if (half == 1) {
            __syncthreads();
            const bf16* kg = QK + (size_t)(ML + b * CTXL) * 2048 + 1024 + 64 * h;
            v4u t[8];
#pragma unroll
            for (int it = 0; it < 4; ++it) { const int n = tid + NTHREADS * it, key = n >> 3, ch = n & 7; t[it] = *(const v4u*)(kg + (size_t)key * 2048 + 8 * ch); }
            const bf16* vg = VT + (size_t)(64 * h) * MT + ML + b * CTXL;
#pragma unroll
            for (int it = 0; it < 4; ++it) { const int n = tid + NTHREADS * it, d = n >> 5, c = n & 31; t[4 + it] = *(const v4u*)(vg + (size_t)d * MT + 8 * c); }
#pragma unroll
            for (int it = 0; it < 4; ++it) { const int n = tid + NTHREADS * it, key = n >> 3, ch = n & 7; *(LAS v4u*)(lds + key * NA_KSTR + ch * 16) = t[it]; }
#pragma unroll
            for (int it = 0; it < 4; ++it) { const int n = tid + NTHREADS * it, d = n >> 5, c = n & 31; *(LAS v4u*)(lds + NA_VCOFF + d * NA_VCSTR + c * 16) = t[4 + it]; }
            __syncthreads();
        }
        const int kbase = half == 0 ? (r0 - Rlo) * 32 : 0;
        const LAS unsigned char* kl = lds + kbase * NA_KSTR + koffl;
        const LAS unsigned char* vl = half == 0 ? lds + NA_VOFF + fr * NA_VSTR + (kbase + 8 * g) * 2 : lds + NA_VCOFF + fr * NA_VCSTR + (8 * g) * 2;
        const int vstr16 = 16 * (half == 0 ? NA_VSTR : NA_VCSTR);
#pragma unroll
        for (int qt = 0; qt < 2; ++qt) {
            f32x4 sc[4][2];
#pragma unroll
            for (int ii = 0; ii < 4; ++ii) {
                const int i = 4 * qt + ii;
                const LAS unsigned char* kp = kl + i * 32 * NA_KSTR;
                f32x4 sa = (f32x4){0.f, 0.f, 0.f, 0.f}, sb = sa;
                sa = MFMA16(*(const LAS bf16x8*)kp, qf[0], sa); sa = MFMA16(*(const LAS bf16x8*)(kp + 64), qf[1], sa);
                sb = MFMA16(*(const LAS bf16x8*)(kp + 4 * NA_KSTR), qf[0], sb); sb = MFMA16(*(const LAS bf16x8*)(kp + 4 * NA_KSTR + 64), qf[1], sb);
                if (half == 0) {
                    const float* bp = rpb + (r0 + i - r + 7) * 31;
#pragma unroll
                    for (int rr = 0; rr < 4; ++rr) { const float b0 = bp[min(max(ibase + rr, 0), 30)], b1 = bp[min(max(ibase + 4 + rr, 0), 30)];
                        sa[rr] = (unsigned)(vbase + rr) < 16u ? sa[rr] + b0 : -1e30f; sb[rr] = (unsigned)(vbase + 4 + rr) < 16u ? sb[rr] + b1 : -1e30f; }
                }
                sc[ii][0] = sa; sc[ii][1] = sb;
            }
            float mx = -1e30f;
#pragma unroll
            for (int ii = 0; ii < 4; ++ii)
#pragma unroll
                for (int t = 0; t < 2; ++t) mx = fmaxf(mx, fmaxf(fmaxf(sc[ii][t][0], sc[ii][t][1]), fmaxf(sc[ii][t][2], sc[ii][t][3])));
            mx = fmaxf(mx, __shfl_xor(mx, 16)); mx = fmaxf(mx, __shfl_xor(mx, 32));
            const float mnew = fmaxf(mrun, mx);
            const float resc = __builtin_amdgcn_exp2f((mrun - mnew) * 1.4426950408889634f);
            mrun = mnew; lsum *= resc;
#pragma unroll
            for (int dt = 0; dt < 4; ++dt) o[dt] = o[dt] * resc;
            const float mneg = -mnew * 1.4426950408889634f;
            float ls = 0.f;
#pragma unroll
            for (int ii = 0; ii < 4; ++ii)
#pragma unroll
                for (int t = 0; t < 2; ++t)
#pragma unroll
                    for (int rr = 0; rr < 4; ++rr) { const float pv = __builtin_amdgcn_exp2f(fmaf(sc[ii][t][rr], 1.4426950408889634f, mneg)); sc[ii][t][rr] = pv; ls += pv; }
            lsum += ls;
#pragma unroll
            for (int ii = 0; ii < 4; ++ii) {
                const bf16x8 pf = pack8(sc[ii][0], sc[ii][1]);
#pragma unroll
                for (int dt = 0; dt < 4; ++dt) o[dt] = MFMA16(*(const LAS bf16x8*)(vl + dt * vstr16 + (4 * qt + ii) * 64), pf, o[dt]);
            }
        }
    }
    lsum += __shfl_xor(lsum, 16); lsum += __shfl_xor(lsum, 32);
    const float rl = 1.0f / lsum;
    bf16* ob = AO + (size_t)tq0 * DM + 64 * h;
#pragma unroll
    for (int dt = 0; dt < 4; ++dt)
        *(v2u*)(ob + (unsigned)(fr * DM + 16 * dt + 4 * g)) = (v2u){pk2(o[dt][0] * rl, o[dt][1] * rl), pk2(o[dt][2] * rl, o[dt][3] * rl)};
    __syncthreads();
}

#ifndef STAGE
#define STAGE 6
#endif
#define GSYNC() xcd_barrier(bar)
#ifndef REP_A
#define REP_A 1
#endif
#ifndef REP_B
#define REP_B 1
#endif
#ifndef REP_MODE
#define REP_MODE 0
#endif
#ifndef REP_G1
#define REP_G1 1
#endif
#ifndef REP_G2
#define REP_G2 1
#endif
#ifndef REP_NORM
#define REP_NORM 1
#endif
#ifndef REP_N
#define REP_N 1
#endif

template <class Epi>
__device__ __forceinline__ void run_gemm(LAS unsigned char* lds, const bf16* A, const bf16* Bt, int M, int N, int K, int G, const Epi& E) {
    pg8::Gemm g{A, Bt, M, N, K}; pg8::StaticOrder S; S.init(M, N, G, (int)blockIdx.x, K);
    pg8::gemm_phase<Epi, pg8::StaticOrder, true, true>(lds, g, S, E);
}
template <class Epi>
__device__ __forceinline__ void run_gemm_splitctx(LAS unsigned char* lds, const bf16* A, const bf16* Bt, int N, int K, int nsplit, int G, const Epi& E) {
    pg8::Gemm g{A, Bt, MT, N, K}; pg8::SplitCtxOrder S; S.init(ML, MC, N, K, G, (int)blockIdx.x, nsplit);
    pg8::gemm_phase<Epi, pg8::SplitCtxOrder, true, true>(lds, g, S, E);
}

__device__ __forceinline__ void ffn_block(KArgs a, LAS unsigned char* lds, const XcdBarrier& bar, int G, int layer, int f, const float* rin_lat, const float* rin_ctx, int nrows, const float* part_in, int npart_in) {
    const float* MODL = (const float*)(a->ws + WS_MOD) + (size_t)layer * 5 * MODW;
    float* hl = a->out; float* hc = (float*)(a->ws + WS_HCTX);
    bf16* XN = (bf16*)(a->ws + WS_XN); bf16* HID = (bf16*)(a->ws + WS_HID);
    const bf16* W1b = (const bf16*)(a->ws + WS_W1) + (size_t)(layer * 2 + f) * 2 * FF * DM;
    const bf16* W2b = (const bf16*)(a->ws + WS_W2) + (size_t)(layer * 2 + f) * DM * FF;
    for (int rep = 1; rep < REP_NORM; ++rep) { norm_phase(rin_lat, rin_ctx, XN, a->in[I_NORMG] + (size_t)(layer * 3 + (f ? 2 : 0)) * DM, MODL, f ? 6 : 0, nrows, G, nullptr, 0, hc); GSYNC(); }
    norm_phase(rin_lat, rin_ctx, XN, a->in[I_NORMG] + (size_t)(layer * 3 + (f ? 2 : 0)) * DM, MODL, f ? 6 : 0, nrows, G, part_in, npart_in, hc);
    GSYNC();
    for (int rep = 0; rep < REP_G1; ++rep) {
    { pg8::EpiSwiglu E{HID, FF}; run_gemm(lds, XN, W1b, nrows, 2 * FF, DM, G, E); }
    GSYNC(); }
    for (int rep = 0; rep < REP_G2; ++rep) {
    { pg8::EpiResid E{rin_lat, rin_ctx, hl, hc, MODL + (f ? 8 : 2) * DM, (float*)(a->ws + WS_PARTF), rep == REP_G2 - 1 ? 0.5f : 0.0f};
      if (nrows == MT) run_gemm_splitctx(lds, HID, W2b, DM, FF, 11, G, E); else run_gemm(lds, HID, W2b, nrows, DM, FF, G, E); }
    GSYNC(); }
}

__global__ void __launch_bounds__(NTHREADS, 2) fwd_megakernel(Args a_unused) {
#define a kargs()
    extern __shared__ __attribute__((aligned(16))) unsigned char lds_raw[];
    LAS unsigned char* lds = (LAS unsigned char*)lds_raw;
    cg::grid_group grid = cg::this_grid();
    const int G = gridDim.x;
#define LANEWAVE() const int tid = opaque_tid(), lane = tid & 63, wave = __builtin_amdgcn_readfirstlane(tid >> 6)
#define hl (a->out)
#define hc ((float*)(a->ws + WS_HCTX))
#define XN ((bf16*)(a->ws + WS_XN))
#define MOD0 ((const float*)(a->ws + WS_MOD))
#define MOD1 (MOD0 + 5 * MODW)

    if (threadIdx.x < 8) ((LAS unsigned*)(lds + BARLDS_OFF))[threadIdx.x] = 0u;
    __syncthreads();
    const XcdBarrier bar = xcd_barrier_post((unsigned*)(a->ws + WS_BAR), (volatile LAS unsigned*)(lds + BARLDS_OFF));

    p0_prologue(a, lds, G);
    grid.sync();
    xcd_barrier_census(bar);

    if (STAGE == 0) {
        const int gtid = blockIdx.x * NTHREADS + opaque_tid(), GT = G * NTHREADS;
        for (int i = gtid; i < ML * DM / 4; i += GT) ((f32x4*)hl)[i] = ((const f32x4*)a->in[I_X])[i];
        GSYNC();
    }
    if (STAGE >= 1) ffn_block(a, lds, bar, G, 0, 0, a->in[I_X], hc, MT, nullptr, 0);
    if (STAGE >= 2) {
        norm_phase(hl, hc, XN, a->in[I_NORMG] + 1 * DM, MOD0, 3, MT, G, (const float*)(a->ws + WS_PARTF), 11, hc);
        GSYNC();
        { pg8::EpiWin E{(bf16*)(a->ws + WS_QKVG), (bf16*)(a->ws + WS_U), (const float*)(a->ws + WS_ROPE)}; run_gemm(lds, XN, (const bf16*)(a->ws + WS_WIN), MT, 2560, DM, G, E); }
        GSYNC();
        for (int rep = 0; rep < REP_A; ++rep) {
        { LANEWAVE(); for (int u = blockIdx.x; u < 544 + 2176; u += G) { if (rep > 0 && ((REP_MODE == 1 && u >= 544) || (REP_MODE == 2 && u < 544))) continue; if (u < 544) r1_unit(a, lds, u); else s1_unit(a, lds + wave * S5_WLDS, (u - 544) * 8 + wave, lane); } }
        GSYNC(); }
        r2_items(a, G); s2_items(a, G);
        GSYNC();
        for (int rep = 0; rep < REP_B; ++rep) {
        { LANEWAVE(); for (int u = blockIdx.x; u < 544 + 1088; u += G) { if (rep > 0 && ((REP_MODE == 1 && u >= 544) || (REP_MODE == 2 && u < 544))) continue; if (u < 544) r3_unit(a, lds, u); else s3_unit(a, lds + wave * S5_WLDS, (u - 544) * 8 + wave, lane); } }
        GSYNC(); }
        { pg8::EpiGlu E{(const bf16*)(a->ws + WS_YS), XN, a->in[I_GLUB]}; run_gemm(lds, (const bf16*)(a->ws + WS_YS), (const bf16*)(a->ws + WS_GLU), MT, 512, 512, G, E); }
        GSYNC();
        { pg8::EpiResid E{hl, hc, hl, hc, MOD0 + 5 * DM, (float*)(a->ws + WS_PARTM), 1.0f}; run_gemm_splitctx(lds, XN, (const bf16*)(a->ws + WS_WOUT), DM, DM, 8, G, E); }
        GSYNC();
    }
    if (STAGE >= 3) ffn_block(a, lds, bar, G, 0, 1, hl, hc, MT, (const float*)(a->ws + WS_PARTM), 8);
    if (STAGE >= 4) ffn_block(a, lds, bar, G, 1, 0, hl, hc, MT, (const float*)(a->ws + WS_PARTF), 11);
    if (STAGE >= 5) {
        norm_phase(hl, hc, XN, a->in[I_NORMG] + 4 * DM, MOD1, 3, MT, G, (const float*)(a->ws + WS_PARTF), 11, hc);
        GSYNC();
        { pg8::EpiBf16S E{(bf16*)(a->ws + WS_QK), 2048, 4, 0.125f}; run_gemm(lds, XN, (const bf16*)(a->ws + WS_WQKV), MT, 2048, DM, G, E); }
        { pg8::EpiBf16S E{(bf16*)(a->ws + WS_VT), MT, 0, 1.0f}; run_gemm(lds, (const bf16*)(a->ws + WS_WQKV) + (size_t)2048 * DM, XN, DM, MT, DM, G, E); }
        GSYNC();
        for (int rep = 0; rep < REP_N; ++rep) {
        for (int u = blockIdx.x; u < 2048; u += G) na_unit(a, lds, u);
        GSYNC(); }
        { pg8::EpiResid E{hl, hc, hl, hc, MOD1 + 5 * DM, nullptr, 1.0f}; run_gemm(lds, XN, (const bf16*)(a->ws + WS_WO), ML, DM, DM, G, E); }
        GSYNC();
    }
    if (STAGE >= 6) ffn_block(a, lds, bar, G, 1, 1, hl, hc, ML, nullptr, 0);
    final_norm_phase(a->out, a->in[I_FINALG], G);
#undef a
#undef hl
#undef hc
#undef XN
#undef MOD0
#undef MOD1
}

extern "C" void kernel_launch(void* const* d_in, const int* in_sizes, int n_in, void* d_out, int out_size, void* d_ws, size_t ws_size, hipStream_t stream) {
    static int grid = 0;
    if (grid == 0) {
        if (n_in != 26 || out_size != ML * DM || ws_size < WS_END) { fprintf(stderr, "kernel_launch: unexpected problem (n_in %d, out %d, ws %zu)\n", n_in, out_size, ws_size); grid = -1; return; }
        int dev = 0, cus = 0, per_cu = 0;
        if (hipGetDevice(&dev) != hipSuccess || hipDeviceGetAttribute(&cus, hipDeviceAttributeMultiprocessorCount, dev) != hipSuccess) { grid = -1; return; }
        if (hipFuncSetAttribute((const void*)fwd_megakernel, hipFuncAttributeMaxDynamicSharedMemorySize, LDS_BYTES) != hipSuccess) { fprintf(stderr, "kernel_launch: hipFuncSetAttribute failed\n"); grid = -1; return; }
        if (hipOccupancyMaxActiveBlocksPerMultiprocessor(&per_cu, (const void*)fwd_megakernel, NTHREADS, LDS_BYTES) != hipSuccess || per_cu < 1) { fprintf(stderr, "kernel_launch: occupancy query failed (%d)\n", per_cu); (void)hipGetLastError(); grid = -1; return; }
        grid = cus * per_cu;
    }
    if (grid < 0) return;
    if (hipMemsetAsync((char*)d_ws + WS_BAR, 0, 16384, stream) != hipSuccess) { fprintf(stderr, "kernel_launch: memset failed\n"); return; }
    Args a{};
    for (int i = 0; i < 26; ++i) a.in[i] = (const float*)d_in[i];
    a.out = (float*)d_out; a.ws = (unsigned char*)d_ws; a.probe = 0; a.pad = 0;
    void* args[] = {&a};
    hipError_t e = hipLaunchCooperativeKernel((const void*)fwd_megakernel, dim3(grid), dim3(NTHREADS), args, LDS_BYTES, stream);
    if (e != hipSuccess) fprintf(stderr, "kernel_launch: cooperative launch failed: %s (grid %d)\n", hipGetErrorString(e), grid);
}
```

Before: 2.227 ms.

## Fuse QK and V-transpose GEMMs, restage retention/S5 operands, use hardware bf16 converts

Merges the NATTEN QK projection and the V-transpose projection into one GEMM phase driven by a combined schedule that skips the unused context query tiles. Retention r3 now stages K and the forward/backward chunk states in LDS instead of reading them from global memory. The S5 B-projection moves to bf16 MFMA blocks, using a new bf16 BBM buffer in place of the fp32 per-lane loops. Software round-to-nearest bf16 packing is replaced by the compiler's native conversion, and unroll pragmas are retuned, including disabling unrolling in the NA kernel loops. Together these aim to cut phase count, global traffic and ALU work, at the cost of bf16 rounding in the S5 input projection and possible register-pressure changes.

```diff
diff --git a/kernel.hip b/kernel.hip
--- a/kernel.hip
+++ b/kernel.hip
@@ -21,8 +21,8 @@
 __host__ __device__ __forceinline__ void stage_rc(int b, int& R, int& C) { const int st = b / 1024, sb = b % 1024, swz = sb ^ (((sb >> 9) & 1) << 5); R = (st >> 1) * 16 + swz / 64; C = (st & 1) * 32 + (swz % 64) / 2; }
 __host__ __device__ __forceinline__ int perm32(int rho) { const int n = rho >> 4, i = rho & 15; return 8 * (i >> 2) + 4 * n + (i & 3); }
 
-struct Unit { int pm, pn, k0, nt, split; };
-struct Gemm { const bf16_t* A; const bf16_t* Bt; int M, N, K; };
+struct Unit { int pm, pn, k0, nt, split, which; };
+struct Gemm { const bf16_t* A; const bf16_t* Bt; int M, N, K; const bf16_t* A2; const bf16_t* Bt2; };
 
 struct StaticOrder {
     int nM, nN, nwg, G, c, ntk;
@@ -31,7 +31,7 @@
         const long L = (long)i * G + c; if (L >= nwg) return false;
         int wgid = (int)L; { const int q = nwg / NXCD, r = nwg % NXCD, xcd = wgid % NXCD, off = wgid / NXCD; wgid = (xcd < r ? xcd * (q + 1) : r * (q + 1) + (xcd - r) * q) + off; }
         const int nig = WGM * nN, gid = wgid / nig, fm = gid * WGM, gsz = (nM - fm) < WGM ? (nM - fm) : WGM;
-        u.pm = fm + ((wgid % nig) % gsz); u.pn = (wgid % nig) / gsz; u.k0 = 0; u.nt = ntk; u.split = 0; return true;
+        u.pm = fm + ((wgid % nig) % gsz); u.pn = (wgid % nig) / gsz; u.k0 = 0; u.nt = ntk; u.split = 0; u.which = 0; return true;
     }
     __device__ __forceinline__ void a_ready(const Unit&) const {}
     __device__ __forceinline__ void done(const Unit&) const {}
@@ -44,7 +44,21 @@
         const long L = (long)i * G + c;
         if (L < lat.nwg) return lat.next(i, u);
         const int q = (int)(L - lat.nwg); if (q >= npieces) return false;
-        const int ks = q % nsplit, t = q / nsplit; u.pn = t % nN; u.pm = lat.nM + t / nN; u.k0 = ks * ntp; u.nt = ntp; u.split = 1; return true;
+        const int ks = q % nsplit, t = q / nsplit; u.pn = t % nN; u.pm = lat.nM + t / nN; u.k0 = ks * ntp; u.nt = ntp; u.split = 1; u.which = 0; return true;
+    }
+    __device__ __forceinline__ void a_ready(const Unit&) const {}
+    __device__ __forceinline__ void done(const Unit&) const {}
+};
+
+struct QkVtOrder {
+    int G, c, ntk; static constexpr int NLATQK = (ML / BM) * 8, NCTXK = (MC / BM) * 4, NVT = 4 * (MT / BM);
+    __host__ __device__ void init(int K, int G_, int c_) { G = G_; c = c_; ntk = K / BK; }
+    __host__ __device__ bool next(int i, Unit& u) const {
+        long L = (long)i * G + c; if (L >= NLATQK + NCTXK + NVT) return false;
+        u.k0 = 0; u.nt = ntk; u.split = 0;
+        if (L < NLATQK) { u.which = 0; u.pm = (int)(L >> 3); u.pn = (int)(L & 7); return true; } L -= NLATQK;
+        if (L < NVT) { u.which = 1; u.pm = (int)(L & 3); u.pn = (int)(L >> 2); return true; } L -= NVT;
+        u.which = 0; u.pm = ML / BM + (int)(L >> 2); u.pn = 4 + (int)(L & 3); return true;
     }
     __device__ __forceinline__ void a_ready(const Unit&) const {}
     __device__ __forceinline__ void done(const Unit&) const {}
@@ -189,6 +203,24 @@
     __device__ __forceinline__ void operator()(const f32x4 (&acc)[2][2][4][2], const Unit& u, int wr, int wc, int fr, int fq) const {
         const int row0 = u.pm * BM + wr * 64 + fr, col0 = u.pn * BM + wc * 32 + 8 * fq;
         const float sc = u.pn < nscale ? scale0 : 1.0f;
+#pragma unroll
+        for (int ai = 0; ai < 2; ++ai)
+#pragma unroll
+            for (int m = 0; m < 4; ++m) { bf16_t* rowp = O + (size_t)(row0 + ai * HALF + m * 16) * ldo + col0;
+#pragma unroll
+                for (int bj = 0; bj < 2; ++bj) { const f32x4 v0 = acc[ai][bj][m][0] * sc, v1 = acc[ai][bj][m][1] * sc;
+                    u32x4 w; w.x = cvt_pk_bf16(v0[0], v0[1]); w.y = cvt_pk_bf16(v0[2], v0[3]); w.z = cvt_pk_bf16(v1[0], v1[1]); w.w = cvt_pk_bf16(v1[2], v1[3]);
+                    *(u32x4*)(rowp + bj * HALF) = w; } }
+    }
+};
+
+struct EpiQkVt {
+    static constexpr bool PERM = true, AFTER_DRAIN = false;
+    bf16_t* QK; bf16_t* VT;
+    __device__ __forceinline__ void operator()(const f32x4 (&acc)[2][2][4][2], const Unit& u, int wr, int wc, int fr, int fq) const {
+        const int row0 = u.pm * BM + wr * 64 + fr, col0 = u.pn * BM + wc * 32 + 8 * fq;
+        bf16_t* O = u.which ? VT : QK; const int ldo = u.which ? MT : 2048;
+        const float sc = (!u.which && u.pn < 4) ? 0.125f : 1.0f;
 #pragma unroll
         for (int ai = 0; ai < 2; ++ai)
 #pragma unroll
@@ -237,7 +269,7 @@
 #pragma unroll
                 for (int n = 0; n < 2; ++n) acc[a][b][m][n] = (f32x4){0.f, 0.f, 0.f, 0.f};
     bf16x8 At[4][2], B0[2][2], B1[2][2];
-    const char* cA = (const char*)g.A + (size_t)cur.pm * tstep + (size_t)cur.k0 * kstep; const char* cB = (const char*)g.Bt + (size_t)cur.pn * tstep + (size_t)cur.k0 * kstep;
+    const char* cA = (const char*)(cur.which ? g.A2 : g.A) + (size_t)cur.pm * tstep + (size_t)cur.k0 * kstep; const char* cB = (const char*)(cur.which ? g.Bt2 : g.Bt) + (size_t)cur.pn * tstep + (size_t)cur.k0 * kstep;
     S.a_ready(cur);
     if constexpr (SP2) {
         PG8_STAGE(PG8_SB(0, 0), cB, voffB); PG8_STAGE(PG8_SB(0, 1), cB + hstep, voffB); PG8_STAGE(PG8_SA(0, 0), cA, voffA); PG8_STAGE(PG8_SA(0, 1), cA + hstep, voffA);
@@ -254,7 +286,7 @@
     }
     for (;;) {
         const bool has_next = S.next(ui + 1, nxt);
-        const char* nA = has_next ? (const char*)g.A + (size_t)nxt.pm * tstep + (size_t)nxt.k0 * kstep : cA; const char* nB = has_next ? (const char*)g.Bt + (size_t)nxt.pn * tstep + (size_t)nxt.k0 * kstep : cB;
+        const char* nA = has_next ? (const char*)(nxt.which ? g.A2 : g.A) + (size_t)nxt.pm * tstep + (size_t)nxt.k0 * kstep : cA; const char* nB = has_next ? (const char*)(nxt.which ? g.Bt2 : g.Bt) + (size_t)nxt.pn * tstep + (size_t)nxt.k0 * kstep : cB;
         const int nt = cur.nt;
         for (int t = 0; t < nt; t += 2) {
             const bool last = (t == nt - 2);
@@ -338,7 +370,8 @@
 constexpr size_t WS_BBR   = WS_LBT + 64 * 1024;
 constexpr size_t WS_BBI   = WS_BBR + 256 * 1024;
 constexpr size_t WS_CM    = WS_BBI + 256 * 1024;
-static_assert(WS_CM + 256 * 1024 <= 4 * MiB, "param block");
+constexpr size_t WS_BBM   = WS_CM + 256 * 1024;
+static_assert(WS_BBM + 256 * 1024 <= 4 * MiB, "param block");
 constexpr size_t WS_W1    = 4 * MiB;
 constexpr size_t WS_W2    = 48 * MiB;
 constexpr size_t WS_WIN   = 70 * MiB;
@@ -376,6 +409,8 @@
 
 __device__ __forceinline__ unsigned f2bf(float f) { unsigned u = __builtin_bit_cast(unsigned, f); return (u + 0x7fffu + ((u >> 16) & 1u)) >> 16; }
 __device__ __forceinline__ unsigned pk2(float lo, float hi) { return f2bf(lo) | (f2bf(hi) << 16); }
+typedef __bf16 bf16x2_t __attribute__((ext_vector_type(2)));
+__device__ __forceinline__ unsigned cvtpk(float lo, float hi) { const f32x2 v = {lo, hi}; const bf16x2_t b = __builtin_convertvector(v, bf16x2_t); return __builtin_bit_cast(unsigned, b); }
 __device__ __forceinline__ float bf2f(unsigned short h) { return __uint_as_float((unsigned)h << 16); }
 __device__ __forceinline__ float blo(unsigned w) { return __uint_as_float(w << 16); }
 __device__ __forceinline__ float bhi(unsigned w) { return __uint_as_float(w & 0xffff0000u); }
@@ -410,13 +445,16 @@
 __device__ __forceinline__ void p0_transpose_item(const float* W, int K, int N, int kind, bf16* WT, LAS float* scr, int item, int lane) {
     const int nblk = N / 32, kb = item / nblk, nb = item % nblk, k0 = 64 * kb, n0 = 32 * nb;
     const int drow = map_row(kind, n0);
-#pragma unroll 8
-    for (int i = 0; i < 32; ++i) { const int kk = 2 * i + (lane >> 5); scr[kk * 33 + (lane & 31)] = W[(size_t)(k0 + kk) * N + n0 + (lane & 31)]; }
+    float wv[32];
+#pragma unroll
+    for (int i = 0; i < 32; ++i) { const int kk = 2 * i + (lane >> 5); wv[i] = W[(size_t)(k0 + kk) * N + n0 + (lane & 31)]; }
+#pragma unroll
+    for (int i = 0; i < 32; ++i) { const int kk = 2 * i + (lane >> 5); scr[kk * 33 + (lane & 31)] = wv[i]; }
     asm volatile("s_waitcnt lgkmcnt(0)" ::: "memory");
     const int c = lane & 7;
 #pragma unroll
     for (int j = 0; j < 4; ++j) { const int n = (lane >> 3) + 8 * j; const LAS float* s = scr + (8 * c) * 33 + n;
-        v4u o; o.x = pk2(s[0 * 33], s[1 * 33]); o.y = pk2(s[2 * 33], s[3 * 33]); o.z = pk2(s[4 * 33], s[5 * 33]); o.w = pk2(s[6 * 33], s[7 * 33]);
+        v4u o; o.x = cvtpk(s[0 * 33], s[1 * 33]); o.y = cvtpk(s[2 * 33], s[3 * 33]); o.z = cvtpk(s[4 * 33], s[5 * 33]); o.w = cvtpk(s[6 * 33], s[7 * 33]);
         *(v4u*)(WT + (size_t)(drow + n) * K + k0 + 8 * c) = o; }
     asm volatile("s_waitcnt lgkmcnt(0)" ::: "memory");
 }
@@ -450,7 +488,7 @@
             const int layer = it / (MODW / 64), n = (it % (MODW / 64)) * 64 + lane;
             const float* wp = a->in[I_WMOD] + (size_t)layer * DM * MODW + n;
             float acc[5] = {0.f, 0.f, 0.f, 0.f, 0.f};
-#pragma unroll 8
+#pragma unroll 16
             for (int kk = 0; kk < 128; ++kk) { const int k = wave * 128 + kk; const float w = wp[(size_t)k * MODW];
                 const f32x4 s0 = *(const LAS f32x4*)(sv + k * 8); const float s4 = sv[k * 8 + 4];
                 acc[0] = fmaf(s0[0], w, acc[0]); acc[1] = fmaf(s0[1], w, acc[1]); acc[2] = fmaf(s0[2], w, acc[2]); acc[3] = fmaf(s0[3], w, acc[3]); acc[4] = fmaf(s4, w, acc[4]); }
@@ -480,10 +518,10 @@
         const float cr = (nr * lr + ni * li) * den, ci = (ni * lr - nr * li) * den;
         for (int k = 0; k < 16; ++k) {
             const float bre = a->in[I_BRE][(size_t)i * 16 + k], bim = a->in[I_BIM][(size_t)i * 16 + k];
-            ((float*)(a->ws + WS_BBR))[((size_t)dg * 16 + k) * 64 + p] = cr * bre - ci * bim;
-            ((float*)(a->ws + WS_BBI))[((size_t)dg * 16 + k) * 64 + p] = cr * bim + ci * bre;
+            ((bf16*)(a->ws + WS_BBM))[((size_t)dg * 128 + 2 * p) * 16 + k] = (bf16)f2bf(cr * bre - ci * bim);
+            ((bf16*)(a->ws + WS_BBM))[((size_t)dg * 128 + 2 * p + 1) * 16 + k] = (bf16)f2bf(cr * bim + ci * bre);
             const float cre = a->in[I_CRE][((size_t)dg * 16 + k) * 64 + p], cim = a->in[I_CIM][((size_t)dg * 16 + k) * 64 + p];
-            ((unsigned*)(a->ws + WS_CM))[((size_t)dg * 16 + k) * 64 + p] = pk2(cre, -cim);
+            ((unsigned*)(a->ws + WS_CM))[((size_t)dg * 16 + k) * 64 + p] = cvtpk(cre, -cim);
         }
     }
     {
@@ -525,7 +563,7 @@
         for (int j = 0; j < 4; ++j) {
             const f32x4 shv = *((const f32x4*)sh + lane + 64 * j), scv = *((const f32x4*)sc + lane + 64 * j);
             const f32x4 y = v[j] * rstd * gv[j] * (scv + 1.0f) + shv;
-            *((v2u*)(XN + (size_t)row * DM) + lane + 64 * j) = (v2u){pk2(y[0], y[1]), pk2(y[2], y[3])};
+            *((v2u*)(XN + (size_t)row * DM) + lane + 64 * j) = (v2u){cvtpk(y[0], y[1]), cvtpk(y[2], y[3])};
         }
     }
 }
@@ -629,7 +667,7 @@
     return (bf16x8){lo[0], lo[1], lo[2], lo[3], hi[0], hi[1], hi[2], hi[3]};
 }
 __device__ __forceinline__ bf16x8 pack8(const f32x4 a, const f32x4 b) {
-    v4u w; w.x = pk2(a[0], a[1]); w.y = pk2(a[2], a[3]); w.z = pk2(b[0], b[1]); w.w = pk2(b[2], b[3]);
+    v4u w; w.x = cvtpk(a[0], a[1]); w.y = cvtpk(a[2], a[3]); w.z = cvtpk(b[0], b[1]); w.w = cvtpk(b[2], b[3]);
     return __builtin_bit_cast(bf16x8, w);
 }
 __device__ __forceinline__ float log_sigmoid(float x) { return -log1pf(expf(-x)); }
@@ -648,8 +686,8 @@
         const v4u kv = *(const v4u*)kp, vv = *(const v4u*)(kp + 512);
         const float wf = expf(lgf * (float)(127 - row)), wb = expf(lgb * (float)row);
         v4u kf, kb;
-        kf.x = pk2(blo(kv.x) * wf, bhi(kv.x) * wf); kf.y = pk2(blo(kv.y) * wf, bhi(kv.y) * wf); kf.z = pk2(blo(kv.z) * wf, bhi(kv.z) * wf); kf.w = pk2(blo(kv.w) * wf, bhi(kv.w) * wf);
-        kb.x = pk2(blo(kv.x) * wb, bhi(kv.x) * wb); kb.y = pk2(blo(kv.y) * wb, bhi(kv.y) * wb); kb.z = pk2(blo(kv.z) * wb, bhi(kv.z) * wb); kb.w = pk2(blo(kv.w) * wb, bhi(kv.w) * wb);
+        kf.x = cvtpk(blo(kv.x) * wf, bhi(kv.x) * wf); kf.y = cvtpk(blo(kv.y) * wf, bhi(kv.y) * wf); kf.z = cvtpk(blo(kv.z) * wf, bhi(kv.z) * wf); kf.w = cvtpk(blo(kv.w) * wf, bhi(kv.w) * wf);
+        kb.x = cvtpk(blo(kv.x) * wb, bhi(kv.x) * wb); kb.y = cvtpk(blo(kv.y) * wb, bhi(kv.y) * wb); kb.z = cvtpk(blo(kv.z) * wb, bhi(kv.z) * wb); kb.w = cvtpk(blo(kv.w) * wb, bhi(kv.w) * wb);
         const unsigned o = off_b(row, ch);
         *(LAS v4u*)(lds + o) = kf; *(LAS v4u*)(lds + 32768 + o) = kb; *(LAS v4u*)(lds + 65536 + o) = vv;
     }
@@ -668,8 +706,8 @@
     const int d0 = 16 * wave + 4 * (lane >> 4);
 #pragma unroll
     for (int c = 0; c < 8; ++c) { const int e = 16 * c + (lane & 15);
-        *(v2u*)(Sf + e * 128 + d0) = (v2u){pk2(accf[c][0], accf[c][1]), pk2(accf[c][2], accf[c][3])};
-        *(v2u*)(Sb + e * 128 + d0) = (v2u){pk2(accb[c][0], accb[c][1]), pk2(accb[c][2], accb[c][3])}; }
+        *(v2u*)(Sf + e * 128 + d0) = (v2u){cvtpk(accf[c][0], accf[c][1]), cvtpk(accf[c][2], accf[c][3])};
+        *(v2u*)(Sb + e * 128 + d0) = (v2u){cvtpk(accb[c][0], accb[c][1]), cvtpk(accb[c][2], accb[c][3])}; }
     __syncthreads();
 }
 
@@ -689,7 +727,7 @@
         { bf16* p = p0;
 #pragma unroll
           for (int i = 0; i < 34; ++i) { if (i == 2) p = p2;
-            *(v2u*)p = (v2u){pk2(st0, st1), pk2(st2, st3)}; p += step; asm volatile("" : "+v"(p));
+            *(v2u*)p = (v2u){cvtpk(st0, st1), cvtpk(st2, st3)}; p += step; asm volatile("" : "+v"(p));
             st0 = fmaf(decay, st0, blo(v[i].x)); st1 = fmaf(decay, st1, bhi(v[i].x)); st2 = fmaf(decay, st2, blo(v[i].y)); st3 = fmaf(decay, st3, bhi(v[i].y)); } }
     }
 }
@@ -699,16 +737,27 @@
     const int s = unit % 34, bh = unit / 34, h = bh & 3, b = bh >> 2, row0 = ret_row0(b, s);
     const bf16* QKVG = (const bf16*)(a->ws + WS_QKVG);
     const float l2f = log_sigmoid(a->in[I_DECAY][h]) * 1.4426950408889634f, l2b = log_sigmoid(a->in[I_DECAY][4 + h]) * 1.4426950408889634f;
-#pragma unroll
-    for (int it = 0; it < 4; ++it) {
-        const int n = tid + NTHREADS * it, row = n >> 4, ch = n & 15;
-        *(LAS v4u*)(lds + off_b(row, ch)) = *(const v4u*)(QKVG + (size_t)(row0 + row) * 2048 + 1024 + 128 * h + 8 * ch);
-    }
-    __syncthreads();
+    const bf16* Sf = (const bf16*)(a->ws + WS_KVS) + ((size_t)(bh * 2 + 0) * 34 + s) * 16384;
+    const bf16* Sb = (const bf16*)(a->ws + WS_KVS) + ((size_t)(bh * 2 + 1) * 34 + s) * 16384;
+    {
+        v4u t[8];
+#pragma unroll
+        for (int it = 0; it < 4; ++it) { const int n = tid + NTHREADS * it, row = n >> 4, ch = n & 15; const bf16* gp = QKVG + (size_t)(row0 + row) * 2048 + 512 + 128 * h + 8 * ch;
+            t[it] = *(const v4u*)(gp + 512); t[4 + it] = *(const v4u*)gp; }
+#pragma unroll
+        for (int it = 0; it < 4; ++it) { const int n = tid + NTHREADS * it, row = n >> 4, ch = n & 15; const unsigned o = off_b(row, ch);
+            *(LAS v4u*)(lds + o) = t[it]; *(LAS v4u*)(lds + 32768 + o) = t[4 + it]; }
+#pragma unroll
+        for (int it = 0; it < 4; ++it) { const int n = tid + NTHREADS * it; t[it] = *(const v4u*)(Sf + (size_t)n * 8); t[4 + it] = *(const v4u*)(Sb + (size_t)n * 8); }
+#pragma unroll
+        for (int it = 0; it < 4; ++it) { const int n = tid + NTHREADS * it, row = n >> 4, ch = n & 15; const unsigned o = off_b(row, ch);
+            *(LAS v4u*)(lds + 65536 + o) = t[it]; *(LAS v4u*)(lds + 98304 + o) = t[4 + it]; }
+    }
     const int fr = lane & 15, g = lane >> 4;
     bf16x8 qf[4];
 #pragma unroll
     for (int ks = 0; ks < 4; ++ks) qf[ks] = *(const bf16x8*)(QKVG + (size_t)(row0 + 16 * wave + fr) * 2048 + 128 * h + 32 * ks + 8 * g);
+    __syncthreads();
     f32x4 acco[8];
 #pragma unroll
     for (int c = 0; c < 8; ++c) acco[c] = (f32x4){0.f, 0.f, 0.f, 0.f};
@@ -717,10 +766,9 @@
     for (int jt = 0; jt < 4; ++jt) {
         f32x4 sa = (f32x4){0.f, 0.f, 0.f, 0.f}, sb = sa;
         const int ja = 32 * jt + 8 * (fr >> 2) + (fr & 3);
-        const bf16* kpa = QKVG + (size_t)(row0 + ja) * 2048 + 512 + 128 * h + 8 * g;
 #pragma unroll
         for (int ks = 0; ks < 4; ++ks) {
-            const bf16x8 ka = *(const bf16x8*)(kpa + 32 * ks), kb = *(const bf16x8*)(kpa + 4 * 2048 + 32 * ks);
+            const bf16x8 ka = *(const LAS bf16x8*)(lds + 32768 + off_b(ja, 4 * ks + g)), kb = *(const LAS bf16x8*)(lds + 32768 + off_b(ja + 4, 4 * ks + g));
             sa = MFMA16(ka, qf[ks], sa); sb = MFMA16(kb, qf[ks], sb);
         }
         f32x4 pa, pb;
@@ -735,8 +783,6 @@
 #pragma unroll
         for (int c = 0; c < 8; ++c) { const bf16x8 vf = tr_frag(lds, lane, c, jt); acco[c] = MFMA16(pf, vf, acco[c]); }
     }
-    const bf16* Sf = (const bf16*)(a->ws + WS_KVS) + ((size_t)(bh * 2 + 0) * 34 + s) * 16384;
-    const bf16* Sb = (const bf16*)(a->ws + WS_KVS) + ((size_t)(bh * 2 + 1) * 34 + s) * 16384;
     float ff[4], fb[4];
 #pragma unroll
     for (int r = 0; r < 4; ++r) { const int i = 16 * wave + 4 * g + r; ff[r] = __builtin_amdgcn_exp2f(l2f * (float)(i + 1)); fb[r] = __builtin_amdgcn_exp2f(l2b * (float)(128 - i)); }
@@ -744,58 +790,74 @@
 #pragma unroll
     for (int c = 0; c < 8; ++c) {
         f32x4 t1 = (f32x4){0.f, 0.f, 0.f, 0.f}, t2 = t1;
-        const int e = 16 * c + fr;
 #pragma unroll
         for (int ks = 0; ks < 4; ++ks) {
-            const bf16x8 s1 = *(const bf16x8*)(Sf + e * 128 + 32 * ks + 8 * g), s2 = *(const bf16x8*)(Sb + e * 128 + 32 * ks + 8 * g);
-            t1 = MFMA16(qf[ks], s1, t1); t2 = MFMA16(qf[ks], s2, t2);
+            const unsigned o = off_b(16 * c + fr, 4 * ks + g);
+            t1 = MFMA16(qf[ks], *(const LAS bf16x8*)(lds + 65536 + o), t1); t2 = MFMA16(qf[ks], *(const LAS bf16x8*)(lds + 98304 + o), t2);
         }
 #pragma unroll
         for (int r = 0; r < 4; ++r) { const float o = acco[c][r] + ff[r] * t1[r] + fb[r] * t2[r]; acco[c][r] = o; ss[r] = fmaf(o, o, ss[r]); }
     }
 #pragma unroll
     for (int r = 0; r < 4; ++r) { float v = ss[r]; v += __shfl_xor(v, 1); v += __shfl_xor(v, 2); v += __shfl_xor(v, 4); v += __shfl_xor(v, 8); ss[r] = rsqrtf(v * (1.0f / 128.0f) + EPS); }
+    __syncthreads();
+    LAS unsigned short* ost = (LAS unsigned short*)(lds + 32768 + wave * 4096);
+#pragma unroll
+    for (int r = 0; r < 4; ++r)
+#pragma unroll
+        for (int c = 0; c < 8; ++c) ost[(4 * g + r) * 128 + 16 * c + fr] = (unsigned short)f2bf(acco[c][r] * ss[r]);
+    asm volatile("s_waitcnt lgkmcnt(0)" ::: "memory");
     bf16* YM = (bf16*)(a->ws + WS_XN);
 #pragma unroll
-    for (int r = 0; r < 4; ++r) { const size_t row = (size_t)(row0 + 16 * wave + 4 * g + r);
-#pragma unroll
-        for (int c = 0; c < 8; ++c) { const int e = 16 * c + fr; const float gt = bf2f(QKVG[row * 2048 + 1536 + 128 * h + e]);
-            YM[row * DM + 128 * h + e] = (bf16)f2bf(acco[c][r] * ss[r] * (gt * __builtin_amdgcn_rcpf(1.0f + __expf(-gt)))); } }
+    for (int it = 0; it < 4; ++it) {
+        const int n = lane + 64 * it, rr = n >> 4, ch = n & 15; const size_t row = (size_t)(row0 + 16 * wave + rr);
+        const v4u ov = *(const LAS v4u*)(ost + rr * 128 + 8 * ch), gv = *(const v4u*)(QKVG + row * 2048 + 1536 + 128 * h + 8 * ch);
+        v4u y;
+        y.x = cvtpk(blo(ov.x) * pg8::fsilu(blo(gv.x)), bhi(ov.x) * pg8::fsilu(bhi(gv.x))); y.y = cvtpk(blo(ov.y) * pg8::fsilu(blo(gv.y)), bhi(ov.y) * pg8::fsilu(bhi(gv.y)));
+        y.z = cvtpk(blo(ov.z) * pg8::fsilu(blo(gv.z)), bhi(ov.z) * pg8::fsilu(bhi(gv.z))); y.w = cvtpk(blo(ov.w) * pg8::fsilu(blo(gv.w)), bhi(ov.w) * pg8::fsilu(bhi(gv.w)));
+        *(v4u*)(YM + row * DM + 128 * h + 8 * ch) = y;
+    }
     __syncthreads();
 }
 
 __device__ __forceinline__ int s5_row0(int b, int c) { return c < 4 ? ML + b * CTXL + 64 * c : b * SEQ + 64 * (c - 4); }
 constexpr int S5_WLDS = 12288;
 
-__device__ __forceinline__ void s5_stage_u(KArgs a, LAS float* us, int rowbase, int g, int lane) {
-    const bf16* up = (const bf16*)(a->ws + WS_U) + (size_t)(rowbase + lane) * 512 + 16 * g;
-    const v4u u0 = *(const v4u*)up, u1 = *(const v4u*)(up + 8);
-    LAS f32x4* d = (LAS f32x4*)(us + lane * 16);
-    d[0] = (f32x4){blo(u0.x), bhi(u0.x), blo(u0.y), bhi(u0.y)}; d[1] = (f32x4){blo(u0.z), bhi(u0.z), blo(u0.w), bhi(u0.w)};
-    d[2] = (f32x4){blo(u1.x), bhi(u1.x), blo(u1.y), bhi(u1.y)}; d[3] = (f32x4){blo(u1.z), bhi(u1.z), blo(u1.w), bhi(u1.w)};
+__device__ __forceinline__ void s5_bu_block(const bf16x8 (&bbm)[8], const bf16* urow  , LAS unsigned char* bu, int fr, int gq) {
+    bf16x8 uf = (bf16x8){0, 0, 0, 0, 0, 0, 0, 0};
+    if (gq < 2) uf = *(const bf16x8*)urow;
+#pragma unroll
+    for (int j = 0; j < 8; ++j) {
+        const f32x4 d = MFMA16(bbm[j], uf, ((f32x4){0.f, 0.f, 0.f, 0.f}));
+        *(LAS v2u*)(bu + fr * 256 + (((2 * j + (gq >> 1)) ^ fr) * 16) + (gq & 1) * 8) = (v2u){cvtpk(d[0], d[1]), cvtpk(d[2], d[3])};
+    }
     asm volatile("s_waitcnt lgkmcnt(0)" ::: "memory");
 }
-#define S5_STEP(t_)  { const LAS f32x4* up_ = (const LAS f32x4*)(us + (t_) * 16); const f32x4 ua = up_[0], ub = up_[1], uc = up_[2], ud = up_[3]; \
-        float br_ = bbr[0] * ua[0], bi_ = bbi[0] * ua[0]; \
-        br_ = fmaf(bbr[1], ua[1], br_); bi_ = fmaf(bbi[1], ua[1], bi_); br_ = fmaf(bbr[2], ua[2], br_); bi_ = fmaf(bbi[2], ua[2], bi_); br_ = fmaf(bbr[3], ua[3], br_); bi_ = fmaf(bbi[3], ua[3], bi_); \
-        br_ = fmaf(bbr[4], ub[0], br_); bi_ = fmaf(bbi[4], ub[0], bi_); br_ = fmaf(bbr[5], ub[1], br_); bi_ = fmaf(bbi[5], ub[1], bi_); br_ = fmaf(bbr[6], ub[2], br_); bi_ = fmaf(bbi[6], ub[2], bi_); br_ = fmaf(bbr[7], ub[3], br_); bi_ = fmaf(bbi[7], ub[3], bi_); \
-        br_ = fmaf(bbr[8], uc[0], br_); bi_ = fmaf(bbi[8], uc[0], bi_); br_ = fmaf(bbr[9], uc[1], br_); bi_ = fmaf(bbi[9], uc[1], bi_); br_ = fmaf(bbr[10], uc[2], br_); bi_ = fmaf(bbi[10], uc[2], bi_); br_ = fmaf(bbr[11], uc[3], br_); bi_ = fmaf(bbi[11], uc[3], bi_); \
-        br_ = fmaf(bbr[12], ud[0], br_); bi_ = fmaf(bbi[12], ud[0], bi_); br_ = fmaf(bbr[13], ud[1], br_); bi_ = fmaf(bbi[13], ud[1], bi_); br_ = fmaf(bbr[14], ud[2], br_); bi_ = fmaf(bbi[14], ud[2], bi_); br_ = fmaf(bbr[15], ud[3], br_); bi_ = fmaf(bbi[15], ud[3], bi_); \
-        const float nr_ = fmaf(lr, xr, fmaf(-li, xi, br_)), ni_ = fmaf(lr, xi, fmaf(li, xr, bi_)); xr = nr_; xi = ni_; }
+#define S5_BUREAD(tl_) ({ const unsigned w_ = *(const LAS unsigned*)(bu + (tl_) * 256 + (((p >> 2) ^ (tl_)) * 16) + (p & 3) * 4); (f32x2){blo(w_), bhi(w_)}; })
+#define S5_UPD(bu_)  { const f32x2 xs_ = (f32x2){xv.y, xv.x}; xv = lrr * xv + (lmi * xs_ + (bu_)); }
 
 __device__ __forceinline__ void s1_unit(KArgs a, LAS unsigned char* wl, int wu, int lane) {
-    const int c = wu % 68, bgd = wu / 68, dir = bgd & 1, g = (bgd >> 1) & 31, b = bgd >> 6, dg = dir * 32 + g, p = lane;
-    LAS float* us = (LAS float*)wl;
-    s5_stage_u(a, us, s5_row0(b, c), g, lane);
-    const f32x2 lb = ((const f32x2*)(a->ws + WS_LB))[dg * 64 + p]; const float lr = lb.x, li = lb.y;
-    float bbr[16], bbi[16];
-#pragma unroll
-    for (int k = 0; k < 16; ++k) { bbr[k] = ((const float*)(a->ws + WS_BBR))[(dg * 16 + k) * 64 + p]; bbi[k] = ((const float*)(a->ws + WS_BBI))[(dg * 16 + k) * 64 + p]; }
-    float xr = 0.f, xi = 0.f;
-    if (dir == 0) { for (int t = 0; t < 64; ++t) S5_STEP(t) }
-    else { for (int t = 63; t >= 0; --t) S5_STEP(t) }
-    ((f32x2*)(a->ws + WS_SF))[(size_t)wu * 64 + p] = (f32x2){xr, xi};
-    asm volatile("s_waitcnt lgkmcnt(0)" ::: "memory");
+    const int c = wu % 68, bgd = wu / 68, dir = bgd & 1, g = (bgd >> 1) & 31, b = bgd >> 6, dg = dir * 32 + g, p = lane, fr = lane & 15, gq = lane >> 4;
+    LAS unsigned char* bu = wl;
+    const f32x2 lb = ((const f32x2*)(a->ws + WS_LB))[dg * 64 + p]; const f32x2 lrr = (f32x2){lb.x, lb.x}, lmi = (f32x2){-lb.y, lb.y};
+    bf16x8 bbm[8];
+#pragma unroll
+    for (int j = 0; j < 8; ++j) { bbm[j] = (bf16x8){0, 0, 0, 0, 0, 0, 0, 0}; if (gq < 2) bbm[j] = *(const bf16x8*)((const bf16*)(a->ws + WS_BBM) + ((size_t)dg * 128 + 16 * j + fr) * 16 + 8 * gq); }
+    const bf16* ub = (const bf16*)(a->ws + WS_U) + (size_t)(s5_row0(b, c) + fr) * 512 + 16 * g + 8 * (gq & 1);
+    f32x2 xv = (f32x2){0.f, 0.f};
+    for (int blk = 0; blk < 4; ++blk) {
+        const int tb = dir ? 3 - blk : blk;
+        s5_bu_block(bbm, ub + (size_t)(16 * tb) * 512, bu, fr, gq);
+        if (dir == 0) {
+#pragma unroll
+            for (int tl = 0; tl < 16; ++tl) { const f32x2 bv = S5_BUREAD(tl); S5_UPD(bv) }
+        } else {
+#pragma unroll
+            for (int tl = 15; tl >= 0; --tl) { const f32x2 bv = S5_BUREAD(tl); S5_UPD(bv) }
+        }
+        asm volatile("s_waitcnt lgkmcnt(0)" ::: "memory");
+    }
+    ((f32x2*)(a->ws + WS_SF))[(size_t)wu * 64 + p] = xv;
 }
 __device__ __forceinline__ void s2_items(KArgs a, int G) {
     const int gtid = blockIdx.x * NTHREADS + opaque_tid(), GT = G * NTHREADS;
@@ -820,33 +882,41 @@
 }
 __device__ __forceinline__ void s3_unit(KArgs a, LAS unsigned char* wl, int wu, int lane) {
     const int c = wu % 68, bg = wu / 68, g = bg & 31, b = bg >> 5, p = lane, fr = lane & 15, gq = lane >> 4;
-    LAS float* us = (LAS float*)wl; LAS unsigned char* xs = wl + 4096;
+    LAS unsigned char* bu = wl; LAS unsigned char* xs = wl + 4096;
     const int rowbase = s5_row0(b, c);
-    s5_stage_u(a, us, rowbase, g, lane);
+    const bf16* ub = (const bf16*)(a->ws + WS_U) + (size_t)(rowbase + fr) * 512 + 16 * g + 8 * (gq & 1);
     f32x4 acc[4];
 #pragma unroll
     for (int i = 0; i < 4; ++i) acc[i] = (f32x4){0.f, 0.f, 0.f, 0.f};
 #pragma unroll
     for (int dir = 0; dir < 2; ++dir) {
         const int dg = dir * 32 + g;
-        const f32x2 lb = ((const f32x2*)(a->ws + WS_LB))[dg * 64 + p]; const float lr = lb.x, li = lb.y;
-        float bbr[16], bbi[16];
-#pragma unroll
-        for (int k = 0; k < 16; ++k) { bbr[k] = ((const float*)(a->ws + WS_BBR))[(dg * 16 + k) * 64 + p]; bbi[k] = ((const float*)(a->ws + WS_BBI))[(dg * 16 + k) * 64 + p]; }
+        const f32x2 lb = ((const f32x2*)(a->ws + WS_LB))[dg * 64 + p]; const f32x2 lrr = (f32x2){lb.x, lb.x}, lmi = (f32x2){-lb.y, lb.y};
+        bf16x8 bbm[8];
+#pragma unroll
+        for (int j = 0; j < 8; ++j) { bbm[j] = (bf16x8){0, 0, 0, 0, 0, 0, 0, 0}; if (gq < 2) bbm[j] = *(const bf16x8*)((const bf16*)(a->ws + WS_BBM) + ((size_t)dg * 128 + 16 * j + fr) * 16 + 8 * gq); }
         bf16x8 cm[4];
 #pragma unroll
         for (int ks = 0; ks < 4; ++ks) cm[ks] = *(const bf16x8*)((const bf16*)(a->ws + WS_CM) + (size_t)(dg * 16 + fr) * 128 + 32 * ks + 8 * gq);
-        const f32x2 x0 = ((const f32x2*)(a->ws + WS_SF))[((size_t)((b * 32 + g) * 2 + dir) * 68 + c) * 64 + p];
-        float xr = x0.x, xi = x0.y;
+        f32x2 xv = ((const f32x2*)(a->ws + WS_SF))[((size_t)((b * 32 + g) * 2 + dir) * 68 + c) * 64 + p];
 #pragma unroll
         for (int half = 0; half < 2; ++half) {
             const int hs = dir ? 1 - half : half;
-            for (int tt = 0; tt < 32; ++tt) {
-                const int tl = dir ? 31 - tt : tt, t = 32 * hs + tl;
-                S5_STEP(t)
-                *(LAS unsigned*)(xs + tl * 256 + (((p >> 2) ^ (tl & 15)) * 16) + (p & 3) * 4) = pk2(xr, xi);
+#pragma unroll
+            for (int q = 0; q < 2; ++q) {
+                const int tq = dir ? 1 - q : q;
+                s5_bu_block(bbm, ub + (size_t)(32 * hs + 16 * tq) * 512, bu, fr, gq);
+#define S5_XST(tl_) *(LAS unsigned*)(xs + (16 * tq + (tl_)) * 256 + (((p >> 2) ^ (tl_)) * 16) + (p & 3) * 4) = cvtpk(xv.x, xv.y);
+                if (dir == 0) {
+#pragma unroll
+                    for (int tl = 0; tl < 16; ++tl) { const f32x2 bv = S5_BUREAD(tl); S5_UPD(bv) S5_XST(tl) }
+                } else {
+#pragma unroll
+                    for (int tl = 15; tl >= 0; --tl) { const f32x2 bv = S5_BUREAD(tl); S5_UPD(bv) S5_XST(tl) }
+                }
+#undef S5_XST
+                asm volatile("s_waitcnt lgkmcnt(0)" ::: "memory");
             }
-            asm volatile("s_waitcnt lgkmcnt(0)" ::: "memory");
 #pragma unroll
             for (int th = 0; th < 2; ++th) {
                 const int row = 16 * th + fr;
@@ -862,11 +932,10 @@
     bf16* YS = (bf16*)(a->ws + WS_YS);
 #pragma unroll
     for (int T4 = 0; T4 < 4; ++T4) {
-        const int t = 16 * T4 + fr; const f32x4 u4 = *(const LAS f32x4*)(us + t * 16 + 4 * gq);
-        const f32x4 y = acc[T4] + dsk * u4;
-        *(v2u*)(YS + (size_t)(rowbase + t) * 512 + 16 * g + 4 * gq) = (v2u){pk2(gelu_tanh(y[0]), gelu_tanh(y[1])), pk2(gelu_tanh(y[2]), gelu_tanh(y[3]))};
-    }
-    asm volatile("s_waitcnt lgkmcnt(0)" ::: "memory");
+        const int t = 16 * T4 + fr; const v2u uw = *(const v2u*)((const bf16*)(a->ws + WS_U) + (size_t)(rowbase + t) * 512 + 16 * g + 4 * gq);
+        const f32x4 y = acc[T4] + dsk * (f32x4){blo(uw.x), bhi(uw.x), blo(uw.y), bhi(uw.y)};
+        *(v2u*)(YS + (size_t)(rowbase + t) * 512 + 16 * g + 4 * gq) = (v2u){cvtpk(gelu_tanh(y[0]), gelu_tanh(y[1])), cvtpk(gelu_tanh(y[2]), gelu_tanh(y[3]))};
+    }
 }
 
 constexpr int NA_KSTR = 144, NA_VSTR = 976, NA_VCSTR = 528;
@@ -906,7 +975,7 @@
     for (int dt = 0; dt < 4; ++dt) o[dt] = (f32x4){0.f, 0.f, 0.f, 0.f};
     float mrun = -1e30f, lsum = 0.f;
     __syncthreads();
-#pragma unroll
+#pragma unroll 1
     for (int half = 0; half < 2; ++half) {
         if (half == 1) {
             __syncthreads();
@@ -927,7 +996,7 @@
         const LAS unsigned char* kl = lds + kbase * NA_KSTR + koffl;
         const LAS unsigned char* vl = half == 0 ? lds + NA_VOFF + fr * NA_VSTR + (kbase + 8 * g) * 2 : lds + NA_VCOFF + fr * NA_VCSTR + (8 * g) * 2;
         const int vstr16 = 16 * (half == 0 ? NA_VSTR : NA_VCSTR);
-#pragma unroll
+#pragma unroll 1
         for (int qt = 0; qt < 2; ++qt) {
             f32x4 sc[4][2];
 #pragma unroll
@@ -978,7 +1047,7 @@
     bf16* ob = AO + (size_t)tq0 * DM + 64 * h;
 #pragma unroll
     for (int dt = 0; dt < 4; ++dt)
-        *(v2u*)(ob + (unsigned)(fr * DM + 16 * dt + 4 * g)) = (v2u){pk2(o[dt][0] * rl, o[dt][1] * rl), pk2(o[dt][2] * rl, o[dt][3] * rl)};
+        *(v2u*)(ob + (unsigned)(fr * DM + 16 * dt + 4 * g)) = (v2u){cvtpk(o[dt][0] * rl, o[dt][1] * rl), cvtpk(o[dt][2] * rl, o[dt][3] * rl)};
     __syncthreads();
 }
 
@@ -1001,6 +1070,9 @@
 #ifndef REP_G2
 #define REP_G2 1
 #endif
+#ifndef REP_P0
+#define REP_P0 1
+#endif
 #ifndef REP_NORM
 #define REP_NORM 1
 #endif
@@ -1010,12 +1082,12 @@
 
 template <class Epi>
 __device__ __forceinline__ void run_gemm(LAS unsigned char* lds, const bf16* A, const bf16* Bt, int M, int N, int K, int G, const Epi& E) {
-    pg8::Gemm g{A, Bt, M, N, K}; pg8::StaticOrder S; S.init(M, N, G, (int)blockIdx.x, K);
+    pg8::Gemm g{A, Bt, M, N, K, A, Bt}; pg8::StaticOrder S; S.init(M, N, G, (int)blockIdx.x, K);
     pg8::gemm_phase<Epi, pg8::StaticOrder, true, true>(lds, g, S, E);
 }
 template <class Epi>
 __device__ __forceinline__ void run_gemm_splitctx(LAS unsigned char* lds, const bf16* A, const bf16* Bt, int N, int K, int nsplit, int G, const Epi& E) {
-    pg8::Gemm g{A, Bt, MT, N, K}; pg8::SplitCtxOrder S; S.init(ML, MC, N, K, G, (int)blockIdx.x, nsplit);
+    pg8::Gemm g{A, Bt, MT, N, K, A, Bt}; pg8::SplitCtxOrder S; S.init(ML, MC, N, K, G, (int)blockIdx.x, nsplit);
     pg8::gemm_phase<Epi, pg8::SplitCtxOrder, true, true>(lds, g, S, E);
 }
 
@@ -1054,6 +1126,7 @@
     __syncthreads();
     const XcdBarrier bar = xcd_barrier_post((unsigned*)(a->ws + WS_BAR), (volatile LAS unsigned*)(lds + BARLDS_OFF));
 
+    for (int rep = 1; rep < REP_P0; ++rep) { p0_prologue(a, lds, G); __syncthreads(); }
     p0_prologue(a, lds, G);
     grid.sync();
     xcd_barrier_census(bar);
@@ -1087,8 +1160,10 @@
     if (STAGE >= 5) {
         norm_phase(hl, hc, XN, a->in[I_NORMG] + 4 * DM, MOD1, 3, MT, G, (const float*)(a->ws + WS_PARTF), 11, hc);
         GSYNC();
-        { pg8::EpiBf16S E{(bf16*)(a->ws + WS_QK), 2048, 4, 0.125f}; run_gemm(lds, XN, (const bf16*)(a->ws + WS_WQKV), MT, 2048, DM, G, E); }
-        { pg8::EpiBf16S E{(bf16*)(a->ws + WS_VT), MT, 0, 1.0f}; run_gemm(lds, (const bf16*)(a->ws + WS_WQKV) + (size_t)2048 * DM, XN, DM, MT, DM, G, E); }
+        { pg8::EpiQkVt E{(bf16*)(a->ws + WS_QK), (bf16*)(a->ws + WS_VT)};
+          pg8::Gemm g{XN, (const bf16*)(a->ws + WS_WQKV), MT, 2048, DM, (const bf16*)(a->ws + WS_WQKV) + (size_t)2048 * DM, XN};
+          pg8::QkVtOrder S; S.init(DM, G, (int)blockIdx.x);
+          pg8::gemm_phase<pg8::EpiQkVt, pg8::QkVtOrder, true, true>(lds, g, S, E); }
         GSYNC();
         for (int rep = 0; rep < REP_N; ++rep) {
         for (int u = blockIdx.x; u < 2048; u += G) na_unit(a, lds, u);
```

Measured after the change: 2.079 ms. 6.6% less time.
